# Kernel tuning notes

Hardware: AMD Instinct MI355X
Metric: run time of the kernel (lower is better)

## Reference

```python
import jax, jax.numpy as jnp
from jax import lax

D_MODEL = 2048
BATCH = 2
SEQ = 16384
DEPTH = 4

MLA_HEADS = 6
MLA_Q_RANK = 512
MLA_KV_RANK = 256
MLA_NOPE = 128
MLA_ROPE = 64
MLA_V = 128
GLA_HEADS = 4
GLA_DK = 64
GLA_DV = 128
GLA_GATE_RANK = 16
GLA_TAU = 16.0
GLA_CHUNK = 64
DSWA_GROUPS = ((128, 1), (512, 4), (2048, 16))
DSWA_HEADS_PER_GROUP = 2
DSWA_HEADS = 6
DSWA_HEAD_DIM = 128
D_FF = 128 * ((8 * D_MODEL // 3 + 127) // 128)
ROPE_THETA = 10000.0
ALIBI_MAX_EXP = 8.0
Q_BLOCK = 128
NORM_EPS = 1e-6
NEG_INF = -1e30
IN_SPLITS = (MLA_Q_RANK, MLA_KV_RANK, MLA_ROPE,
             GLA_HEADS * GLA_DK, GLA_HEADS * GLA_DK, GLA_HEADS * GLA_DV, GLA_GATE_RANK, GLA_HEADS * GLA_DV,
             DSWA_HEADS * DSWA_HEAD_DIM, DSWA_HEADS * DSWA_HEAD_DIM, DSWA_HEADS * DSWA_HEAD_DIM,
             D_MODEL, D_MODEL, D_MODEL)
D_IN = sum(IN_SPLITS)


def rms_norm(x, g):
    xf = x.astype(jnp.float32)
    y = xf * lax.rsqrt(jnp.mean(xf * xf, axis=-1, keepdims=True) + NORM_EPS)
    return (y * g.astype(jnp.float32)).astype(x.dtype)


def swiglu(h, w_gate, w_up, w_down):
    return (jax.nn.silu(h @ w_gate) * (h @ w_up)) @ w_down


def split_columns(u):
    idx, acc = [], 0
    for s in IN_SPLITS[:-1]:
        acc += s
        idx.append(acc)
    return jnp.split(u, idx, axis=-1)


def apply_rope(x, positions):
    half = x.shape[-1] // 2
    inv_freq = ROPE_THETA ** (-jnp.arange(half, dtype=jnp.float32) / half)
    ang = positions.astype(jnp.float32)[..., None] * inv_freq
    cos = jnp.cos(ang)[:, :, None, :]
    sin = jnp.sin(ang)[:, :, None, :]
    xf = x.astype(jnp.float32)
    x1, x2 = xf[..., :half], xf[..., half:]
    return jnp.concatenate([x1 * cos - x2 * sin, x1 * sin + x2 * cos], axis=-1).astype(x.dtype)


def causal_dense_attention(q, k, v, scale):
    B, S, H, Dk = q.shape
    Dv = v.shape[-1]
    nb = S // Q_BLOCK
    qb = q.reshape(B, nb, Q_BLOCK, H, Dk).transpose(1, 0, 3, 2, 4)
    kt = k.transpose(0, 2, 1, 3)
    vt = v.transpose(0, 2, 1, 3)
    key_pos = jnp.arange(S)

    def one_block(args):
        i, q_blk = args
        s = jnp.einsum('bhqd,bhkd->bhqk', q_blk, kt, preferred_element_type=jnp.float32) * scale
        q_pos = i * Q_BLOCK + jnp.arange(Q_BLOCK)
        s = jnp.where(key_pos[None, :] <= q_pos[:, None], s, NEG_INF)
        p = jax.nn.softmax(s, axis=-1)
        return jnp.einsum('bhqk,bhkd->bhqd', p.astype(v.dtype), vt)

    out = lax.map(one_block, (jnp.arange(nb), qb))
    return out.transpose(1, 0, 3, 2, 4).reshape(B, S, H, Dv)


def mla_attention(c_q, c_kv, k_rope, positions, g_cq, g_ckv, w_uq, w_ukv, g_q, g_k):
    B, S, _ = c_q.shape
    c_q = rms_norm(c_q, g_cq)
    c_kv = rms_norm(c_kv, g_ckv)
    q = (c_q @ w_uq).reshape(B, S, MLA_HEADS, MLA_NOPE + MLA_ROPE)
    kv = (c_kv @ w_ukv).reshape(B, S, MLA_HEADS, MLA_NOPE + MLA_V)
    k_nope, v = kv[..., :MLA_NOPE], kv[..., MLA_NOPE:]
    k = jnp.concatenate([k_nope, jnp.broadcast_to(k_rope[:, :, None, :], (B, S, MLA_HEADS, MLA_ROPE))], axis=-1)
    q = rms_norm(q, g_q)
    k = rms_norm(k, g_k)
    q = jnp.concatenate([q[..., :MLA_NOPE], apply_rope(q[..., MLA_NOPE:], positions)], axis=-1)
    k = jnp.concatenate([k[..., :MLA_NOPE], apply_rope(k[..., MLA_NOPE:], positions)], axis=-1)
    out = causal_dense_attention(q, k, v, (MLA_NOPE + MLA_ROPE) ** -0.5)
    return out.reshape(B, S, MLA_HEADS * MLA_V)


def gla_mixer(q, k, v, gate_lr, r, w_gate2, b_gate2, g_o):
    B, S, _ = q.shape
    H, DK, DV, C = GLA_HEADS, GLA_DK, GLA_DV, GLA_CHUNK
    n = S // C
    log_a = jax.nn.log_sigmoid((gate_lr @ w_gate2 + b_gate2).astype(jnp.float32)) / GLA_TAU

    def chunks(t, d):
        return t.astype(jnp.float32).reshape(B, n, C, H, d).transpose(1, 0, 3, 2, 4)

    qc = chunks(q, DK) * (DK ** -0.5)
    kc, vc, ac = chunks(k, DK), chunks(v, DV), chunks(log_a, DK)
    causal = jnp.tril(jnp.ones((C, C), dtype=bool))[:, :, None]

    def step(state, inp):
        qi, ki, vi, ai = inp
        b = jnp.cumsum(ai, axis=-2)
        diff = b[:, :, :, None, :] - b[:, :, None, :, :]
        decay = jnp.exp(jnp.where(causal, diff, -jnp.inf))
        attn = jnp.einsum('bhtd,bhsd,bhtsd->bhts', qi, ki, decay)
        o = attn @ vi + jnp.einsum('bhtd,bhde->bhte', qi * jnp.exp(b), state)
        b_end = b[:, :, -1:, :]
        new_state = jnp.exp(b_end[:, :, 0, :])[..., None] * state + jnp.einsum('bhsd,bhse->bhde', ki * jnp.exp(b_end - b), vi)
        return new_state, o

    state0 = jnp.zeros((B, H, DK, DV), jnp.float32)
    _, o = lax.scan(step, state0, (qc, kc, vc, ac))
    o = o.transpose(1, 0, 3, 2, 4).reshape(B, S, H, DV)
    o = rms_norm(o, g_o).reshape(B, S, H * DV)
    return (o * jax.nn.silu(r.astype(jnp.float32))).astype(v.dtype)


def dilated_group_attention(q, k, v, slopes, window, dilation):
    B, S, H, D = q.shape
    w = window // dilation
    nblk = -(-S // window)
    s_pad = nblk * window

    def to_blocks(t):
        t = jnp.pad(t, ((0, 0), (0, s_pad - S), (0, 0), (0, 0)))
        return t.reshape(B, nblk, w, dilation, H, D)

    def with_prev(t):
        prev = jnp.pad(t[:, :-1], ((0, 0), (1, 0), (0, 0), (0, 0), (0, 0), (0, 0)))
        return jnp.concatenate([prev, t], axis=2)

    qb = to_blocks(q)
    kk = with_prev(to_blocks(k))
    vv = with_prev(to_blocks(v))
    scores = jnp.einsum('bnirhd,bnjrhd->bnrhij', qb, kk, preferred_element_type=jnp.float32) * (D ** -0.5)
    i = jnp.arange(w)[:, None]
    j = jnp.arange(2 * w)[None, :]
    steps = w + i - j
    blk = jnp.arange(nblk)[:, None, None]
    valid = (steps >= 0) & (steps <= w) & ((blk > 0) | (j >= w))
    bias = -slopes.astype(jnp.float32)[:, None, None] * (steps * dilation).astype(jnp.float32)
    scores = jnp.where(valid[None, :, None, None], scores + bias[None, None, None], NEG_INF)
    lse = jax.nn.logsumexp(scores, axis=-1)
    probs = jnp.exp(scores - lse[..., None])
    out = jnp.einsum('bnrhij,bnjrhd->bnirhd', probs.astype(v.dtype), vv)
    out = out.reshape(B, s_pad, H, D)[:, :S]
    lse = lse.transpose(0, 1, 4, 2, 3).reshape(B, s_pad, H)[:, :S]
    return out, lse


def dilated_swa_mixer(q, k, v, g_q, g_k):
    B, S, _ = q.shape
    q = rms_norm(q.reshape(B, S, DSWA_HEADS, DSWA_HEAD_DIM), g_q)
    k = rms_norm(k.reshape(B, S, DSWA_HEADS, DSWA_HEAD_DIM), g_k)
    v = v.reshape(B, S, DSWA_HEADS, DSWA_HEAD_DIM)
    slopes = 2.0 ** (-ALIBI_MAX_EXP * jnp.arange(1, DSWA_HEADS + 1, dtype=jnp.float32) / DSWA_HEADS)
    outs, lses = [], []
    for gi, (window, dilation) in enumerate(DSWA_GROUPS):
        sl = slice(gi * DSWA_HEADS_PER_GROUP, (gi + 1) * DSWA_HEADS_PER_GROUP)
        o, l = dilated_group_attention(q[:, :, sl], k[:, :, sl], v[:, :, sl], slopes[sl], window, dilation)
        outs.append(o)
        lses.append(l)
    wts = jax.nn.softmax(jnp.stack(lses, axis=0), axis=0)
    y = jnp.einsum('gbsh,gbshd->bshd', wts.astype(v.dtype), jnp.stack(outs, axis=0))
    return y.reshape(B, S, DSWA_HEADS_PER_GROUP * DSWA_HEAD_DIM)


def setup_inputs(seed: int = 0) -> dict:
    key = jax.random.key(seed)
    ks = jax.random.split(key, 32)

    def w(k, fan_in, fan_out):
        return jax.random.normal(k, (DEPTH, fan_in, fan_out), jnp.float32) * (fan_in ** -0.5)

    def gain(k, n):
        return 1.0 + 0.02 * jax.random.normal(k, (DEPTH, n), jnp.float32)

    x = jax.random.normal(ks[0], (BATCH, SEQ, D_MODEL), jnp.float32)
    offsets = jax.random.randint(ks[1], (BATCH, 1), 0, 4096, dtype=jnp.int32)
    positions = (offsets + jnp.arange(SEQ, dtype=jnp.int32)[None, :]).astype(jnp.int32)
    return {
        'x': x,
        'positions': positions,
        'ffn1_norm': gain(ks[2], D_MODEL),
        'ffn1_w_gate': w(ks[3], D_MODEL, D_FF),
        'ffn1_w_up': w(ks[4], D_MODEL, D_FF),
        'ffn1_w_down': w(ks[5], D_FF, D_MODEL),
        'mix_norm': gain(ks[6], D_MODEL),
        'w_in': w(ks[7], D_MODEL, D_IN),
        'mla_cq_norm': gain(ks[8], MLA_Q_RANK),
        'mla_ckv_norm': gain(ks[9], MLA_KV_RANK),
        'mla_w_uq': w(ks[10], MLA_Q_RANK, MLA_HEADS * (MLA_NOPE + MLA_ROPE)),
        'mla_w_ukv': w(ks[11], MLA_KV_RANK, MLA_HEADS * (MLA_NOPE + MLA_V)),
        'mla_q_norm': gain(ks[12], MLA_NOPE + MLA_ROPE),
        'mla_k_norm': gain(ks[13], MLA_NOPE + MLA_ROPE),
        'gla_w_gate2': w(ks[14], GLA_GATE_RANK, GLA_HEADS * GLA_DK),
        'gla_b_gate2': 0.1 * jax.random.normal(ks[15], (DEPTH, GLA_HEADS * GLA_DK), jnp.float32),
        'gla_o_norm': gain(ks[16], GLA_DV),
        'dswa_q_norm': gain(ks[17], DSWA_HEAD_DIM),
        'dswa_k_norm': gain(ks[18], DSWA_HEAD_DIM),
        'w_branch_a': w(ks[19], MLA_HEADS * MLA_V, D_MODEL),
        'w_branch_b': w(ks[20], GLA_HEADS * GLA_DV, D_MODEL),
        'w_branch_c': w(ks[21], DSWA_HEADS_PER_GROUP * DSWA_HEAD_DIM, D_MODEL),
        'w_out': w(ks[22], D_MODEL, D_MODEL),
        'ffn2_norm': gain(ks[23], D_MODEL),
        'ffn2_w_gate': w(ks[24], D_MODEL, D_FF),
        'ffn2_w_up': w(ks[25], D_MODEL, D_FF),
        'ffn2_w_down': w(ks[26], D_FF, D_MODEL),
    }


def reference(x, positions, ffn1_norm, ffn1_w_gate, ffn1_w_up, ffn1_w_down, mix_norm, w_in,
              mla_cq_norm, mla_ckv_norm, mla_w_uq, mla_w_ukv, mla_q_norm, mla_k_norm,
              gla_w_gate2, gla_b_gate2, gla_o_norm, dswa_q_norm, dswa_k_norm,
              w_branch_a, w_branch_b, w_branch_c, w_out,
              ffn2_norm, ffn2_w_gate, ffn2_w_up, ffn2_w_down):
    for l in range(DEPTH):
        x = x + 0.5 * swiglu(rms_norm(x, ffn1_norm[l]), ffn1_w_gate[l], ffn1_w_up[l], ffn1_w_down[l])
        h = rms_norm(x, mix_norm[l])
        (c_q, c_kv, k_rope, q_b, k_b, v_b, gate_lr, r_b,
         q_c, k_c, v_c, g_a, g_b, g_c) = split_columns(h @ w_in[l])
        y_a = mla_attention(c_q, c_kv, k_rope, positions, mla_cq_norm[l], mla_ckv_norm[l],
                            mla_w_uq[l], mla_w_ukv[l], mla_q_norm[l], mla_k_norm[l])
        y_b = gla_mixer(q_b, k_b, v_b, gate_lr, r_b, gla_w_gate2[l], gla_b_gate2[l], gla_o_norm[l])
        y_c = dilated_swa_mixer(q_c, k_c, v_c, dswa_q_norm[l], dswa_k_norm[l])
        merged = (jax.nn.sigmoid(g_a) * (y_a @ w_branch_a[l])
                  + jax.nn.sigmoid(g_b) * (y_b @ w_branch_b[l])
                  + jax.nn.sigmoid(g_c) * (y_c @ w_branch_c[l]))
        x = x + merged @ w_out[l]
        x = x + 0.5 * swiglu(rms_norm(x, ffn2_norm[l]), ffn2_w_gate[l], ffn2_w_up[l], ffn2_w_down[l])
    return x
```

## Files before the change

kernel.hip:

```cpp
#include <hip/hip_runtime.h>
#include <cstdio>
#include <cstdint>

#ifndef PG8_ASM_STAGE
#define PG8_ASM_STAGE 0
#endif
#ifndef MK_SINGLE
#define MK_SINGLE 1
#endif

__device__ __forceinline__ int lane_id_v() { int x; asm volatile("v_mbcnt_lo_u32_b32 %0, -1, 0\n\tv_mbcnt_hi_u32_b32 %0, -1, %0" : "=v"(x)); return x; }
namespace pg8 {
#define PG8_LAS __attribute__((address_space(3)))
typedef unsigned short bf16_t;
typedef short bf16x8 __attribute__((ext_vector_type(8)));
typedef float f32x4 __attribute__((ext_vector_type(4)));
typedef unsigned u32x4 __attribute__((ext_vector_type(4)));
constexpr int BM = 256, BK = 64, HALF = 128, HTB = HALF * BK * 2  , STAGE_BYTES = 8 * HTB, NXCD = 8, WGM = 8;

__host__ __device__ __forceinline__ int lds_byte(int r, int c) { const int st = (r >> 4) * 2 + (c >> 5), rr = r & 15, cc = c & 31, ob = rr * 64 + cc * 2; return st * 1024 + (ob ^ (((ob >> 9) & 1) << 5)); }
__host__ __device__ __forceinline__ void stage_rc(int b, int& R, int& C) { const int st = b / 1024, sb = b % 1024, swz = sb ^ (((sb >> 9) & 1) << 5); R = (st >> 1) * 16 + swz / 64; C = (st & 1) * 32 + (swz % 64) / 2; }
__host__ __device__ __forceinline__ int perm32(int rho) { const int n = rho >> 4, i = rho & 15; return 8 * (i >> 2) + 4 * n + (i & 3); }

struct Unit { int pm, pn; };
struct Gemm { const bf16_t* A; const bf16_t* Bt; int M, N, K, lda; };

struct StaticOrder {
    int nM, nN, nwg, G, c;
    __host__ __device__ void init(int M, int N, int G_, int c_) { nM = M / BM; nN = N / BM; nwg = nM * nN; G = G_; c = c_; }
    __host__ __device__ bool next(int i, Unit& u) const {
        const long L = (long)i * G + c; if (L >= nwg) return false;
        int wgid = (int)L; { const int q = nwg / NXCD, r = nwg % NXCD, xcd = wgid % NXCD, off = wgid / NXCD; wgid = (xcd < r ? xcd * (q + 1) : r * (q + 1) + (xcd - r) * q) + off; }
        const int nig = WGM * nN, gid = wgid / nig, fm = gid * WGM, gsz = (nM - fm) < WGM ? (nM - fm) : WGM;
        u.pm = fm + ((wgid % nig) % gsz); u.pn = (wgid % nig) / gsz; return true;
    }
    __device__ __forceinline__ void a_ready(const Unit&) const {}
    __device__ __forceinline__ void done(const Unit&) const {}
};
__device__ __forceinline__ unsigned cvt_pk_bf16(float lo, float hi) { unsigned r; asm volatile("v_cvt_pk_bf16_f32 %0, %1, %2" : "=v"(r) : "v"(lo), "v"(hi)); return r; }

template <class Epi, class Sched, bool ALIGN_EPI = false, bool SP2 = false>
__device__ __forceinline__ void gemm_phase(PG8_LAS unsigned char* lds, const Gemm g, const Sched& S, const Epi& E, const int wv) {
    int tid_ = wv * 64 + lane_id_v(); asm volatile("" : "+v"(tid_));
    const int tid = tid_, wid = __builtin_amdgcn_readfirstlane(tid >> 6), lane = tid & 63, wr = wid >> 2, wc = wid & 3, fr = lane & 15, fq = lane >> 4;
    const int K = g.K, nt = K / BK;
    unsigned voffA[2], voffB[2];
#pragma unroll
    for (int i = 0; i < 2; ++i) { int R, C; stage_rc(tid * 16 + i * 8192, R, C); const int Rb = Epi::PERM ? ((R & ~31) + perm32(R & 31)) : R;
        voffA[i] = (unsigned)(R * g.lda + C) * 2u; voffB[i] = (unsigned)(Rb * K + C) * 2u; }
    const size_t kstep = (size_t)(BK * 2);
    const size_t hstep = (size_t)HALF * K * 2, hstepA = (size_t)HALF * g.lda * 2;
    const size_t tstep = 2 * hstep, tstepA = 2 * hstepA;
    const unsigned ldsw = (unsigned)wid * 1024u;
    const int aoff = lds_byte(wr * 64 + fr, fq * 8), boff = lds_byte(wc * 32 + fr, fq * 8);
#define PG8_SA(b, h) (((b) * 2 + (h)) * HTB)
#define PG8_SB(b, h) ((4 + (b) * 2 + (h)) * HTB)
#if PG8_ASM_STAGE
#define PG8_STAGE(bufoff, gbase, voff) do { const unsigned m0a_ = (unsigned)(size_t)(lds + (bufoff)) + ldsw; const char* gb_ = (const char*)(gbase); \
        asm volatile("s_mov_b32 m0, %2\n\ts_nop 0\n\tglobal_load_lds_dwordx4 %0, %1" :: "v"((voff)[0]), "s"(gb_), "s"(m0a_) : "memory", "m0"); \
        asm volatile("s_add_i32 m0, %2, 0x2000\n\ts_nop 0\n\tglobal_load_lds_dwordx4 %0, %1" :: "v"((voff)[1]), "s"(gb_), "s"(m0a_) : "memory", "m0", "scc"); } while (0)
#else
#define PG8_STAGE(bufoff, gbase, voff) do { _Pragma("unroll") for (int _i = 0; _i < 2; ++_i) \
        __builtin_amdgcn_global_load_lds((const unsigned*)((const char*)(gbase) + (voff)[_i]), (PG8_LAS unsigned*)(lds + (bufoff) + ldsw + _i * 8192), 16, 0, 0); } while (0)
#endif
#define PG8_LDA(dst, b, h) do { _Pragma("unroll") for (int m = 0; m < 4; ++m) _Pragma("unroll") for (int k = 0; k < 2; ++k) dst[m][k] = *(const PG8_LAS bf16x8*)(lds + PG8_SA(b, h) + aoff + m * 2048 + k * 1024); } while (0)
#define PG8_LDB(dst, b, h) do { _Pragma("unroll") for (int n = 0; n < 2; ++n) _Pragma("unroll") for (int k = 0; k < 2; ++k) dst[n][k] = *(const PG8_LAS bf16x8*)(lds + PG8_SB(b, h) + boff + n * 2048 + k * 1024); } while (0)
#define PG8_MMA(ai, bj, At, Bt) do { __builtin_amdgcn_s_setprio(1); _Pragma("unroll") for (int m = 0; m < 4; ++m) _Pragma("unroll") for (int n = 0; n < 2; ++n) _Pragma("unroll") for (int k = 0; k < 2; ++k) \
        acc[ai][bj][m][n] = __builtin_amdgcn_mfma_f32_16x16x32_bf16(Bt[n][k], At[m][k], acc[ai][bj][m][n], 0, 0, 0); __builtin_amdgcn_s_setprio(0); } while (0)
#define PG8_WAIT_V(n) asm volatile("s_waitcnt vmcnt(" #n ")" ::: "memory")
#define PG8_WAIT_L(n) asm volatile("s_waitcnt lgkmcnt(" #n ")" ::: "memory")
#define PG8_BAR __builtin_amdgcn_s_barrier()
#define PG8_SCHED __builtin_amdgcn_sched_barrier(0)
    Unit cur, nxt; int ui = 0;
    if (!S.next(0, cur)) return;
    f32x4 acc[2][2][4][2];
#pragma unroll
    for (int a = 0; a < 2; ++a)
#pragma unroll
        for (int b = 0; b < 2; ++b)
#pragma unroll
            for (int m = 0; m < 4; ++m)
#pragma unroll
                for (int n = 0; n < 2; ++n) acc[a][b][m][n] = (f32x4){0.f, 0.f, 0.f, 0.f};
    bf16x8 At[4][2], B0[2][2], B1[2][2];
    const char* cA = (const char*)g.A + (size_t)cur.pm * tstepA; const char* cB = (const char*)g.Bt + (size_t)cur.pn * tstep;
    S.a_ready(cur);
    if constexpr (SP2) {
        PG8_STAGE(PG8_SB(0, 0), cB, voffB); PG8_STAGE(PG8_SB(0, 1), cB + hstep, voffB); PG8_STAGE(PG8_SA(0, 0), cA, voffA); PG8_STAGE(PG8_SA(0, 1), cA + hstepA, voffA);
        if (wr == 1) PG8_BAR;
        PG8_WAIT_V(2); PG8_BAR;
        PG8_STAGE(PG8_SB(1, 0), cB + kstep, voffB); PG8_STAGE(PG8_SA(1, 0), cA + kstep, voffA); PG8_STAGE(PG8_SB(1, 1), cB + hstep + kstep, voffB);
        PG8_WAIT_V(6); PG8_BAR;
    } else {
        PG8_STAGE(PG8_SB(0, 0), cB, voffB); PG8_STAGE(PG8_SA(0, 0), cA, voffA); PG8_STAGE(PG8_SB(0, 1), cB + hstep, voffB); PG8_STAGE(PG8_SA(0, 1), cA + hstepA, voffA);
        if (wr == 1) PG8_BAR;
        PG8_WAIT_V(4); PG8_BAR;
        PG8_STAGE(PG8_SB(1, 0), cB + kstep, voffB); PG8_STAGE(PG8_SA(1, 0), cA + kstep, voffA); PG8_STAGE(PG8_SB(1, 1), cB + hstep + kstep, voffB);
        PG8_WAIT_V(6); PG8_BAR;
    }
    for (;;) {
        const bool has_next = S.next(ui + 1, nxt);
        const char* nA = has_next ? (const char*)g.A + (size_t)nxt.pm * tstepA : cA; const char* nB = has_next ? (const char*)g.Bt + (size_t)nxt.pn * tstep : cB;
        for (int t = 0; t < nt; t += 2) {
            const bool last = (t == nt - 2);
            const char* a1 = cA + (size_t)(t + 1) * kstep;
            const char* a2 = last ? nA : cA + (size_t)(t + 2) * kstep; const char* b2 = last ? nB : cB + (size_t)(t + 2) * kstep;
            const char* a3 = a2 + kstep; const char* b3 = b2 + kstep;
            if (last && has_next) S.a_ready(nxt);
            if constexpr (SP2) {
            PG8_LDB(B0, 0, 0); PG8_LDB(B1, 0, 1); PG8_SCHED; PG8_LDA(At, 0, 0); PG8_STAGE(PG8_SA(1, 1), a1 + hstepA, voffA);
            PG8_WAIT_V(8); PG8_WAIT_L(0); PG8_BAR; PG8_MMA(0, 0, At, B0); PG8_MMA(0, 1, At, B1); PG8_BAR; PG8_SCHED;
            PG8_LDA(At, 0, 1); PG8_STAGE(PG8_SB(0, 0), b2, voffB); PG8_STAGE(PG8_SB(0, 1), b2 + hstep, voffB); PG8_STAGE(PG8_SA(0, 0), a2, voffA);
            PG8_WAIT_V(8); PG8_WAIT_L(0); PG8_BAR; PG8_MMA(1, 0, At, B0); PG8_MMA(1, 1, At, B1); PG8_BAR; PG8_SCHED;
            PG8_LDB(B0, 1, 0); PG8_LDB(B1, 1, 1); PG8_SCHED; PG8_LDA(At, 1, 0); PG8_STAGE(PG8_SA(0, 1), a2 + hstepA, voffA);
            PG8_WAIT_V(8); PG8_WAIT_L(0); PG8_BAR; PG8_MMA(0, 0, At, B0); PG8_MMA(0, 1, At, B1); PG8_BAR; PG8_SCHED;
            PG8_LDA(At, 1, 1); PG8_STAGE(PG8_SB(1, 0), b3, voffB); PG8_STAGE(PG8_SB(1, 1), b3 + hstep, voffB); PG8_STAGE(PG8_SA(1, 0), a3, voffA);
            PG8_WAIT_V(8); PG8_WAIT_L(0); PG8_BAR; PG8_MMA(1, 0, At, B0); PG8_MMA(1, 1, At, B1); PG8_BAR; PG8_SCHED;
            } else {
            PG8_LDB(B0, 0, 0); PG8_SCHED; PG8_LDA(At, 0, 0); PG8_STAGE(PG8_SA(1, 1), a1 + hstepA, voffA);
            PG8_WAIT_L(8); PG8_BAR; PG8_WAIT_L(0); PG8_MMA(0, 0, At, B0); PG8_BAR; PG8_SCHED;
            PG8_LDB(B1, 0, 1); PG8_STAGE(PG8_SB(0, 0), b2, voffB);
            PG8_BAR; PG8_WAIT_L(0); PG8_MMA(0, 1, At, B1); PG8_BAR;
            PG8_LDA(At, 0, 1); PG8_STAGE(PG8_SA(0, 0), a2, voffA);
            PG8_BAR; PG8_WAIT_L(0); PG8_MMA(1, 0, At, B0); PG8_BAR; PG8_SCHED;
            PG8_STAGE(PG8_SB(0, 1), b2 + hstep, voffB);
            PG8_WAIT_V(6); PG8_BAR; PG8_MMA(1, 1, At, B1); PG8_BAR;
            PG8_LDB(B0, 1, 0); PG8_SCHED; PG8_LDA(At, 1, 0); PG8_STAGE(PG8_SA(0, 1), a2 + hstepA, voffA);
            PG8_WAIT_L(8); PG8_BAR; PG8_WAIT_L(0); PG8_MMA(0, 0, At, B0); PG8_BAR; PG8_SCHED;
            PG8_LDB(B1, 1, 1); PG8_STAGE(PG8_SB(1, 0), b3, voffB);
            PG8_BAR; PG8_WAIT_L(0); PG8_MMA(0, 1, At, B1); PG8_BAR;
            PG8_LDA(At, 1, 1); PG8_STAGE(PG8_SA(1, 0), a3, voffA);
            PG8_BAR; PG8_WAIT_L(0); PG8_MMA(1, 0, At, B0); PG8_BAR; PG8_SCHED;
            PG8_STAGE(PG8_SB(1, 1), b3 + hstep, voffB);
            PG8_WAIT_V(6); PG8_BAR; PG8_MMA(1, 1, At, B1); PG8_BAR;
            }
        }
        if constexpr (ALIGN_EPI) { if (wr == 0) PG8_BAR; }
        if constexpr (!Epi::AFTER_DRAIN) { const int ln_ = lane_id_v(); E(acc, cur, wr, wc, ln_ & 15, ln_ >> 4); S.done(cur); }
        if (!has_next) break;
#pragma unroll
        for (int a = 0; a < 2; ++a)
#pragma unroll
            for (int b = 0; b < 2; ++b)
#pragma unroll
                for (int m = 0; m < 4; ++m)
#pragma unroll
                    for (int n = 0; n < 2; ++n) acc[a][b][m][n] = (f32x4){0.f, 0.f, 0.f, 0.f};
        cur = nxt; cA = nA; cB = nB; ++ui;
        if constexpr (ALIGN_EPI) { if (wr == 1) PG8_BAR; }
    }
    PG8_WAIT_V(0);
    if constexpr (!ALIGN_EPI) { if (wr == 0) PG8_BAR; }
    PG8_BAR;
    if constexpr (Epi::AFTER_DRAIN) { E.fused(acc, cur, wr, wc, fr, fq, lds, wid, lane); S.done(cur); }
#undef PG8_SA
#undef PG8_SB
#undef PG8_STAGE
#undef PG8_LDA
#undef PG8_LDB
#undef PG8_MMA
#undef PG8_WAIT_V
#undef PG8_WAIT_L
#undef PG8_BAR
#undef PG8_SCHED
}

constexpr float NORM_EPS = 1e-6f;
__device__ __forceinline__ float row_rstd(const float* ssq, int row, int fq) {
    const f32x4 a = *(const f32x4*)(ssq + (size_t)row * 32 + fq * 8), b = *(const f32x4*)(ssq + (size_t)row * 32 + fq * 8 + 4);
    float s = ((a[0] + a[1]) + (a[2] + a[3])) + ((b[0] + b[1]) + (b[2] + b[3]));
    s += __shfl_xor(s, 16); s += __shfl_xor(s, 32);
    return rsqrtf(s * (1.0f / 2048.0f) + NORM_EPS);
}
__device__ __forceinline__ float fsigmoid(float x) { return __builtin_amdgcn_rcpf(1.0f + __expf(-x)); }
__device__ __forceinline__ u32x4 pack8(const f32x4 v0, const f32x4 v1) { u32x4 w; w.x = cvt_pk_bf16(v0[0], v0[1]); w.y = cvt_pk_bf16(v0[2], v0[3]); w.z = cvt_pk_bf16(v1[0], v1[1]); w.w = cvt_pk_bf16(v1[2], v1[3]); return w; }
__device__ __forceinline__ void unpack8(const u32x4 w, f32x4& v0, f32x4& v1) {
    v0[0] = __uint_as_float(w.x << 16); v0[1] = __uint_as_float(w.x & 0xffff0000u); v0[2] = __uint_as_float(w.y << 16); v0[3] = __uint_as_float(w.y & 0xffff0000u);
    v1[0] = __uint_as_float(w.z << 16); v1[1] = __uint_as_float(w.z & 0xffff0000u); v1[2] = __uint_as_float(w.w << 16); v1[3] = __uint_as_float(w.w & 0xffff0000u); }

struct EpiSwiGLU {
    static constexpr bool PERM = true, AFTER_DRAIN = false;
    const float* ssq; bf16_t* H; int ldh;
    __device__ __forceinline__ void operator()(const f32x4 (&acc)[2][2][4][2], const Unit& u, int wr, int wc, int fr, int fq) const {
        const int row0 = u.pm * BM + wr * 64 + fr, col0 = u.pn * HALF + wc * 32 + 8 * fq;
        float rs[2][4];
#pragma unroll
        for (int ai = 0; ai < 2; ++ai)
#pragma unroll
            for (int m = 0; m < 4; ++m) rs[ai][m] = row_rstd(ssq, row0 + ai * HALF + m * 16, fq);
#pragma unroll
        for (int ai = 0; ai < 2; ++ai)
#pragma unroll
            for (int m = 0; m < 4; ++m) { const int row = row0 + ai * HALF + m * 16; const float r = rs[ai][m];
                f32x4 h0, h1;
#pragma unroll
                for (int j = 0; j < 4; ++j) { const float g0 = acc[ai][0][m][0][j] * r, g1 = acc[ai][0][m][1][j] * r;
                    h0[j] = g0 * fsigmoid(g0) * (acc[ai][1][m][0][j] * r); h1[j] = g1 * fsigmoid(g1) * (acc[ai][1][m][1][j] * r); }
                *(u32x4*)(H + (size_t)row * ldh + col0) = pack8(h0, h1); }
    }
};
struct EpiResid {
    static constexpr bool PERM = true, AFTER_DRAIN = false;
    const float* base; float* out; bf16_t* xb; float* ssq; float alpha;
    __device__ __forceinline__ void operator()(const f32x4 (&acc)[2][2][4][2], const Unit& u, int wr, int wc, int fr, int fq) const {
        const int row0 = u.pm * BM + wr * 64 + fr, col0 = u.pn * BM + wc * 32 + 8 * fq;
#pragma unroll
        for (int ai = 0; ai < 2; ++ai) {
            f32x4 bv[4][2][2];
#pragma unroll
            for (int m = 0; m < 4; ++m)
#pragma unroll
                for (int bj = 0; bj < 2; ++bj) { const size_t off = (size_t)(row0 + ai * HALF + m * 16) * 2048 + col0 + bj * HALF;
                    bv[m][bj][0] = *(const f32x4*)(base + off); bv[m][bj][1] = *(const f32x4*)(base + off + 4); }
#pragma unroll
            for (int m = 0; m < 4; ++m) { const int row = row0 + ai * HALF + m * 16; float ss = 0.f;
#pragma unroll
                for (int bj = 0; bj < 2; ++bj) { const size_t off = (size_t)row * 2048 + col0 + bj * HALF;
                    const f32x4 v0 = bv[m][bj][0] + acc[ai][bj][m][0] * alpha, v1 = bv[m][bj][1] + acc[ai][bj][m][1] * alpha;
                    *(f32x4*)(out + off) = v0; *(f32x4*)(out + off + 4) = v1;
                    ss += ((v0[0] * v0[0] + v0[1] * v0[1]) + (v0[2] * v0[2] + v0[3] * v0[3])) + ((v1[0] * v1[0] + v1[1] * v1[1]) + (v1[2] * v1[2] + v1[3] * v1[3]));
                    *(u32x4*)(xb + off) = pack8(v0, v1); }
                ss += __shfl_xor(ss, 16); ss += __shfl_xor(ss, 32);
                if (fq == 0) ssq[(size_t)row * 32 + u.pn * 4 + wc] = ss; }
            asm volatile("" ::: "memory"); }
    }
};
struct EpiWin {
    static constexpr bool PERM = true, AFTER_DRAIN = false;
    const float* ssq; bf16_t* u1; bf16_t* u2; int ld1, ld2;
    __device__ __forceinline__ void operator()(const f32x4 (&acc)[2][2][4][2], const Unit& u, int wr, int wc, int fr, int fq) const {
        const int row0 = u.pm * BM + wr * 64 + fr; const int mode = u.pn < 17 ? 0 : (u.pn < 19 ? 1 : 2);
        bf16_t* dst = mode == 2 ? u2 : u1; const int ld = mode == 2 ? ld2 : ld1; const int col0 = (mode == 2 ? (u.pn - 19) : u.pn) * BM + wc * 32 + 8 * fq;
        float rsv[2][4];
#pragma unroll
        for (int ai = 0; ai < 2; ++ai)
#pragma unroll
            for (int m = 0; m < 4; ++m) rsv[ai][m] = row_rstd(ssq, row0 + ai * HALF + m * 16, fq);
#pragma unroll
        for (int ai = 0; ai < 2; ++ai)
#pragma unroll
            for (int m = 0; m < 4; ++m) { const int row = row0 + ai * HALF + m * 16; const float rs = rsv[ai][m];
#pragma unroll
                for (int bj = 0; bj < 2; ++bj) { f32x4 v0 = acc[ai][bj][m][0] * rs, v1 = acc[ai][bj][m][1] * rs;
                    if (mode == 1) {
#pragma unroll
                        for (int j = 0; j < 4; ++j) { v0[j] = v0[j] * fsigmoid(v0[j]); v1[j] = v1[j] * fsigmoid(v1[j]); } }
                    else if (mode == 2) {
#pragma unroll
                        for (int j = 0; j < 4; ++j) { v0[j] = fsigmoid(v0[j]); v1[j] = fsigmoid(v1[j]); } }
                    *(u32x4*)(dst + (size_t)row * ld + col0 + bj * HALF) = pack8(v0, v1); } }
    }
};
struct EpiBf16 {
    static constexpr bool PERM = true, AFTER_DRAIN = false;
    bf16_t* O; int ldc;
    __device__ __forceinline__ void operator()(const f32x4 (&acc)[2][2][4][2], const Unit& u, int wr, int wc, int fr, int fq) const {
        const int row0 = u.pm * BM + wr * 64 + fr, col0 = u.pn * BM + wc * 32 + 8 * fq;
#pragma unroll
        for (int ai = 0; ai < 2; ++ai)
#pragma unroll
            for (int m = 0; m < 4; ++m) { bf16_t* rowp = O + (size_t)(row0 + ai * HALF + m * 16) * ldc + col0;
#pragma unroll
                for (int bj = 0; bj < 2; ++bj) *(u32x4*)(rowp + bj * HALF) = pack8(acc[ai][bj][m][0], acc[ai][bj][m][1]); }
    }
};
struct EpiF32 {
    static constexpr bool PERM = false, AFTER_DRAIN = false;
    float* C; int ldc;
    __device__ __forceinline__ void operator()(const f32x4 (&acc)[2][2][4][2], const Unit& u, int wr, int wc, int fr, int fq) const {
        const int row0 = u.pm * BM + wr * 64 + fr, col0 = u.pn * BM + wc * 32 + 4 * fq;
#pragma unroll
        for (int ai = 0; ai < 2; ++ai)
#pragma unroll
            for (int m = 0; m < 4; ++m) { float* rowp = C + (size_t)(row0 + ai * HALF + m * 16) * ldc + col0;
#pragma unroll
                for (int bj = 0; bj < 2; ++bj)
#pragma unroll
                    for (int n = 0; n < 2; ++n) *(f32x4*)(rowp + bj * HALF + n * 16) = acc[ai][bj][m][n]; }
    }
};
template <int MODE> struct EpiMerge {
    static constexpr bool PERM = true, AFTER_DRAIN = false;
    const bf16_t* gate; int ldg; float* m32; bf16_t* mb;
    __device__ __forceinline__ void operator()(const f32x4 (&acc)[2][2][4][2], const Unit& u, int wr, int wc, int fr, int fq) const {
        const int row0 = u.pm * BM + wr * 64 + fr, col0 = u.pn * BM + wc * 32 + 8 * fq;
#pragma unroll
        for (int ai = 0; ai < 2; ++ai)
#pragma unroll
            for (int mp = 0; mp < 2; ++mp) {
                u32x4 gw[2][2]; f32x4 mv[2][2][2];
#pragma unroll
                for (int mi = 0; mi < 2; ++mi)
#pragma unroll
                    for (int bj = 0; bj < 2; ++bj) { const int row = row0 + ai * HALF + (2 * mp + mi) * 16, col = col0 + bj * HALF; const size_t off = (size_t)row * 2048 + col;
                        gw[mi][bj] = *(const u32x4*)(gate + (size_t)row * ldg + col);
                        if (MODE >= 1) { mv[mi][bj][0] = *(const f32x4*)(m32 + off); mv[mi][bj][1] = *(const f32x4*)(m32 + off + 4); } }
#pragma unroll
                for (int mi = 0; mi < 2; ++mi)
#pragma unroll
                    for (int bj = 0; bj < 2; ++bj) { const int m = 2 * mp + mi; const int row = row0 + ai * HALF + m * 16, col = col0 + bj * HALF; const size_t off = (size_t)row * 2048 + col;
                        f32x4 g0, g1; unpack8(gw[mi][bj], g0, g1);
                        f32x4 v0 = g0 * acc[ai][bj][m][0], v1 = g1 * acc[ai][bj][m][1];
                        if (MODE >= 1) { v0 += mv[mi][bj][0]; v1 += mv[mi][bj][1]; }
                        if (MODE <= 1) { *(f32x4*)(m32 + off) = v0; *(f32x4*)(m32 + off + 4) = v1; }
                        else *(u32x4*)(mb + off) = pack8(v0, v1); }
                asm volatile("" ::: "memory"); }
    }
};
}

#define GAS __attribute__((address_space(1)))
#define LAS __attribute__((address_space(3)))
typedef unsigned short bf16_t;
typedef short bf16x8 __attribute__((ext_vector_type(8)));
typedef short s16x4 __attribute__((ext_vector_type(4)));
typedef float f32x4 __attribute__((ext_vector_type(4)));
typedef float f32x16 __attribute__((ext_vector_type(16)));
typedef unsigned u32x4 __attribute__((ext_vector_type(4)));
typedef unsigned u32x2 __attribute__((ext_vector_type(2)));
#define LDS_WAIT() asm volatile("s_waitcnt lgkmcnt(0)" ::: "memory")
#define VM_WAIT() asm volatile("s_waitcnt vmcnt(0)" ::: "memory")
#define SBAR() __builtin_amdgcn_sched_barrier(0)
__device__ __forceinline__ unsigned f2bf(float f) { unsigned u = __builtin_bit_cast(unsigned, f); return (u + 0x7fffu + ((u >> 16) & 1u)) >> 16; }
__device__ __forceinline__ float bf2f(bf16_t b) { return __uint_as_float(((unsigned)b) << 16); }
__device__ __forceinline__ unsigned pk2(float lo, float hi) { return f2bf(lo) | (f2bf(hi) << 16); }
__device__ __forceinline__ float wave_sum(float v) {
#pragma unroll
    for (int o = 1; o < 64; o <<= 1) v += __shfl_xor(v, o);
    return v;
}

constexpr int NB = 2, SEQ = 16384, MTOK = NB * SEQ, DM = 2048, FF = 5504, DEPTH = 4;
constexpr int NGU = 2 * FF, NIN = 11008, U1W = 4864, U2W = 6144;
constexpr int C_CQ = 0, C_CKV = 512, C_QB = 768, C_KB = 1024, C_VB = 1280, C_QC = 1792, C_KC = 2560, C_VC = 3328, C_KROPE = 4096, C_GLR = 4160, C_RB = 4352;
constexpr int QRAW_LD = 1280, KVRAW_LD = 1536;
constexpr float EPS = 1e-6f, LOG2E = 1.4426950408889634f, LN2 = 0.6931471805599453f;
constexpr float QS_MLA = 0.07216878364870322f * LOG2E;
constexpr float QS_DSWA = 0.08838834764831845f * LOG2E;

namespace att {
constexpr int SHM_V = 64 * 128 * 2;
constexpr int K_OFF = 2 * SHM_V;
template <int DQK> struct Geo { static constexpr int KP = DQK * 2 + 16, SHM_K = 64 * KP, NCH = DQK / 8, NKST = (64 * NCH) / 512, WS_OFF = K_OFF + 2 * SHM_K; };
__device__ __forceinline__ int v_st(int k, int c) { const int kk = (k & ~0xC) | ((k & 4) << 1) | ((k & 8) >> 1); return ((kk >> 3) * 4 + (c >> 5)) * 512 + ((kk & 7) * 32 + (c & 31)) * 2; }
__device__ __forceinline__ int v_rd_base(int lane) { return ((lane & 3) << 3) | (((lane >> 2) & 3) << 6) | (((lane >> 4) & 1) << 5) | (((lane >> 5) & 1) << 8); }
constexpr int v_rd_off(int d0, int ks, int half) { return d0 * 512 + ks * 4096 + half * 2048; }
__device__ __forceinline__ int crow(int r, int hi) { return (r & 3) + 8 * (r >> 2) + 4 * hi; }
__device__ __forceinline__ unsigned cvtpk(float lo, float hi) { unsigned r; asm volatile("v_cvt_pk_bf16_f32 %0, %1, %2" : "=v"(r) : "v"(lo), "v"(hi)); return r; }

__device__ __forceinline__ void pv_tile(f32x16* o, int vb, bf16x8 pa0, bf16x8 pa1, bf16x8 pa2, bf16x8 pa3) {
#define TRRD(dst, off) asm volatile("ds_read_b64_tr_b16 %0, %1 offset:%2" : "=&v"(dst) : "v"(vb), "i"(off) : "memory")
#define PV_D0(d0) do { s16x4 l0, l1, l2, l3, h0, h1, h2, h3; constexpr int b_ = v_rd_off(d0, 0, 0); \
        TRRD(l0, b_); TRRD(h0, b_ + 2048); TRRD(l1, b_ + 4096); TRRD(h1, b_ + 6144); TRRD(l2, b_ + 8192); TRRD(h2, b_ + 10240); TRRD(l3, b_ + 12288); TRRD(h3, b_ + 14336); \
        asm volatile("s_waitcnt lgkmcnt(0)" ::: "memory"); SBAR(); \
        o[d0] = __builtin_amdgcn_mfma_f32_32x32x16_bf16(pa0, (bf16x8){l0[0], l0[1], l0[2], l0[3], h0[0], h0[1], h0[2], h0[3]}, o[d0], 0, 0, 0); \
        o[d0] = __builtin_amdgcn_mfma_f32_32x32x16_bf16(pa1, (bf16x8){l1[0], l1[1], l1[2], l1[3], h1[0], h1[1], h1[2], h1[3]}, o[d0], 0, 0, 0); \
        o[d0] = __builtin_amdgcn_mfma_f32_32x32x16_bf16(pa2, (bf16x8){l2[0], l2[1], l2[2], l2[3], h2[0], h2[1], h2[2], h2[3]}, o[d0], 0, 0, 0); \
        o[d0] = __builtin_amdgcn_mfma_f32_32x32x16_bf16(pa3, (bf16x8){l3[0], l3[1], l3[2], l3[3], h3[0], h3[1], h3[2], h3[3]}, o[d0], 0, 0, 0); } while (0)
    PV_D0(0); PV_D0(1); PV_D0(2); PV_D0(3);
#undef PV_D0
#undef TRRD
}

struct AUnit { const bf16_t* Q; const bf16_t* K; const bf16_t* V; bf16_t* O; float* lse; size_t qpitch, kpitch, vpitch, opitch, lsepitch; int q0, j_lo, j_hi; float bias_c; };

template <int DQK, int MODE>
__device__ __forceinline__ void attn_unit(LAS unsigned char* lds, const AUnit& u, const int wv) {
    using G = Geo<DQK>;
    int tid_ = wv * 64 + lane_id_v(); asm volatile("" : "+v"(tid_));
    const int tid = tid_, wid = __builtin_amdgcn_readfirstlane(tid >> 6), lane = tid & 63, r32 = lane & 31, hi = lane >> 5;
    LAS unsigned char* V_lds = lds; LAS unsigned char* K_lds = lds + K_OFF;
    LAS float* wsl = (LAS float*)(lds + G::WS_OFF) + wid * 64; LAS float* li_l = wsl; LAS float* al_l = wsl + 32;
    bf16x8 qr[DQK / 16];
    { const bf16_t* qrow = u.Q + (size_t)(wid * 32 + r32) * u.qpitch + hi * 8;
#pragma unroll
      for (int d0 = 0; d0 < DQK / 16; ++d0) qr[d0] = *(const bf16x8*)(qrow + d0 * 16); }
    float m_reg = -1e30f, l_reg = 0.f; f32x16 o[4] = {};
    bf16x8 stk[G::NKST], stv0, stv1;
    const int sr = tid >> 4, sc = (tid & 15) * 8, vst0 = v_st(sr, sc), vst1 = v_st(32 + sr, sc);
    const int vb0 = (int)(size_t)V_lds + v_rd_base(lane);
    const int qlo = u.q0 + wid * 32, qj = qlo + r32;
#define ST_LOAD(t) do { const int k0_ = (t) * 64; _Pragma("unroll") for (int i_ = 0; i_ < G::NKST; ++i_) { const int cid_ = tid + 512 * i_, row_ = cid_ / G::NCH, ch_ = cid_ % G::NCH; \
            stk[i_] = *(const bf16x8*)(u.K + (size_t)(k0_ + row_) * u.kpitch + ch_ * 8); } \
        stv0 = *(const bf16x8*)(u.V + (size_t)(k0_ + sr) * u.vpitch + sc); stv1 = *(const bf16x8*)(u.V + (size_t)(k0_ + 32 + sr) * u.vpitch + sc); } while (0)
#define ST_WRITE(bf) do { _Pragma("unroll") for (int i_ = 0; i_ < G::NKST; ++i_) { const int cid_ = tid + 512 * i_, row_ = cid_ / G::NCH, ch_ = cid_ % G::NCH; \
            *(LAS bf16x8*)(K_lds + (bf) * G::SHM_K + row_ * G::KP + ch_ * 16) = stk[i_]; } \
        *(LAS bf16x8*)(V_lds + (bf) * SHM_V + vst0) = stv0; *(LAS bf16x8*)(V_lds + (bf) * SHM_V + vst1) = stv1; } while (0)
    ST_LOAD(u.j_lo);
    for (int t = u.j_lo; t < u.j_hi; ++t) {
        const int buf = (t - u.j_lo) & 1;
        VM_WAIT(); ST_WRITE(buf);
        __syncthreads();
        if (t + 1 < u.j_hi) ST_LOAD(t + 1);
        f32x16 p0 = {}, p1 = {};
        { const LAS unsigned char* kb = K_lds + buf * G::SHM_K + r32 * G::KP + hi * 16;
#pragma unroll
          for (int d0 = 0; d0 < DQK / 16; ++d0) { const bf16x8 b0 = *(const LAS bf16x8*)(kb + d0 * 32), b1 = *(const LAS bf16x8*)(kb + 32 * G::KP + d0 * 32);
              p0 = __builtin_amdgcn_mfma_f32_32x32x16_bf16(b0, qr[d0], p0, 0, 0, 0);
              p1 = __builtin_amdgcn_mfma_f32_32x32x16_bf16(b1, qr[d0], p1, 0, 0, 0); } }
        const float NEG = -__builtin_inff(); const int kb0 = t * 64;
        if (MODE == 0) {
            if (kb0 + 63 > qlo) {
#pragma unroll
                for (int r = 0; r < 16; ++r) { const int key = kb0 + (r & 3) + 8 * (r >> 2) + 4 * hi; if (key > qj) p0[r] = NEG; if (key + 32 > qj) p1[r] = NEG; } }
        } else {
#pragma unroll
            for (int r = 0; r < 16; ++r) { const int dist = qj - (kb0 + (r & 3) + 8 * (r >> 2) + 4 * hi), dist2 = dist - 32;
                p0[r] = ((unsigned)dist <= 128u) ? p0[r] - u.bias_c * (float)dist : NEG;
                p1[r] = ((unsigned)dist2 <= 128u) ? p1[r] - u.bias_c * (float)dist2 : NEG; }
        }
        float pmax = p0[0];
#pragma unroll
        for (int r = 1; r < 16; ++r) pmax = fmaxf(pmax, p0[r]);
#pragma unroll
        for (int r = 0; r < 16; ++r) pmax = fmaxf(pmax, p1[r]);
        { auto rr = __builtin_amdgcn_permlane32_swap(__float_as_uint(pmax), __float_as_uint(pmax), false, false); pmax = fmaxf(__uint_as_float(rr[0]), __uint_as_float(rr[1])); }
        const float mn = fmaxf(m_reg, pmax); const float alpha = __builtin_amdgcn_exp2f(m_reg - mn); m_reg = mn;
#pragma unroll
        for (int r = 0; r < 16; ++r) { p0[r] = __builtin_amdgcn_exp2f(p0[r] - mn); p1[r] = __builtin_amdgcn_exp2f(p1[r] - mn); }
        float ps = 0.f;
#pragma unroll
        for (int r = 0; r < 16; ++r) ps += p0[r] + p1[r];
        { auto rr = __builtin_amdgcn_permlane32_swap(__float_as_uint(ps), __float_as_uint(ps), false, false); ps = __uint_as_float(rr[0]) + __uint_as_float(rr[1]); }
        l_reg = l_reg * alpha + ps;
        bf16x8 pa0, pa1, pa2, pa3;
#define PK4(P, B_, OUT) do { unsigned a0 = cvtpk(P[B_ + 0], P[B_ + 1]), a1 = cvtpk(P[B_ + 2], P[B_ + 3]); unsigned b0 = cvtpk(P[B_ + 4], P[B_ + 5]), b1 = cvtpk(P[B_ + 6], P[B_ + 7]); \
        auto r0 = __builtin_amdgcn_permlane32_swap(a0, b0, false, false); auto r1 = __builtin_amdgcn_permlane32_swap(a1, b1, false, false); \
        u32x4 w = {r0[0], r1[0], r0[1], r1[1]}; OUT = *reinterpret_cast<bf16x8*>(&w); } while (0)
        PK4(p0, 0, pa0); PK4(p0, 8, pa1); PK4(p1, 0, pa2); PK4(p1, 8, pa3);
#undef PK4
        if (__any(alpha < 1.f)) { if (hi == 0) al_l[r32] = alpha; LDS_WAIT();
#pragma unroll
            for (int r = 0; r < 16; ++r) { const float a = al_l[(r & 3) + 8 * (r >> 2) + 4 * hi];
#pragma unroll
                for (int d = 0; d < 4; ++d) o[d][r] *= a; } }
        pv_tile(o, vb0 + buf * SHM_V, pa0, pa1, pa2, pa3);
    }
    if (hi == 0) li_l[r32] = l_reg; LDS_WAIT();
    float rli[16];
#pragma unroll
    for (int r = 0; r < 16; ++r) rli[r] = __builtin_amdgcn_rcpf(li_l[(r & 3) + 8 * (r >> 2) + 4 * hi]);
    bf16_t* Ow = u.O + (size_t)(wid * 32) * u.opitch;
#pragma unroll
    for (int r = 0; r < 16; ++r) { const int orow = (r & 3) + 8 * (r >> 2) + 4 * hi;
#pragma unroll
        for (int d0 = 0; d0 < 4; ++d0) { const float v = o[d0][r] * rli[r]; const float vn = __shfl_xor(v, 1);
            if ((r32 & 1) == 0) *(unsigned*)(Ow + (size_t)orow * u.opitch + d0 * 32 + r32) = cvtpk(v, vn); } }
    if (MODE == 1) { if (hi == 0) u.lse[(size_t)(wid * 32 + r32) * u.lsepitch] = (m_reg + __log2f(l_reg)) * LN2; }
    __syncthreads();
#undef ST_LOAD
#undef ST_WRITE
}
}

constexpr size_t al256(size_t x) { return (x + 255) & ~(size_t)255; }
constexpr size_t WS_CTL = 0, CTL_BYTES = 1u << 20;
constexpr size_t WS_ROPE = WS_CTL + CTL_BYTES;
constexpr size_t WS_SSQ = WS_ROPE + al256((size_t)MTOK * 64 * 4);
constexpr size_t WS_XB = WS_SSQ + al256((size_t)MTOK * 32 * 4);
constexpr size_t WS_W = WS_XB + al256((size_t)MTOK * DM * 2);
constexpr size_t W_GU1 = 0, W_D1 = W_GU1 + (size_t)NGU * DM, W_IN = W_D1 + (size_t)DM * FF, W_UQ = W_IN + (size_t)NIN * DM, W_UKV = W_UQ + (size_t)1280 * 512,
                 W_A = W_UKV + (size_t)1536 * 256, W_B = W_A + (size_t)DM * 768, W_C = W_B + (size_t)DM * 512, W_OUT = W_C + (size_t)DM * 256, W_GU2 = W_OUT + (size_t)DM * DM,
                 W_D2 = W_GU2 + (size_t)NGU * DM, W_END = W_D2 + (size_t)DM * FF;
constexpr size_t WS_R1 = WS_W + al256(W_END * 2);
constexpr size_t WS_R2 = WS_R1 + al256((size_t)MTOK * U2W * 2);
constexpr size_t WS_QKV = WS_R2 + al256((size_t)MTOK * U1W * 2);
constexpr size_t QKV_Q = 0, QKV_K = (size_t)NB * 6 * SEQ * 192 * 2, QKV_V = 2 * QKV_K, QKV_END = QKV_V + (size_t)NB * 6 * SEQ * 128 * 2;
constexpr size_t WS_R3 = WS_QKV + al256(QKV_END);
constexpr size_t R3_QRAW = 0, R3_KVRAW = (size_t)MTOK * QRAW_LD * 2, R3_RAW_END = R3_KVRAW + (size_t)MTOK * KVRAW_LD * 2;
constexpr size_t R3_YA = 0, R3_YB = R3_YA + (size_t)MTOK * 768 * 2, R3_YC = R3_YB + (size_t)MTOK * 512 * 2, R3_DO = R3_YC + (size_t)MTOK * 256 * 2, R3_LSE = R3_DO + (size_t)MTOK * 768 * 2;
constexpr size_t R3_END = (R3_LSE + (size_t)MTOK * 6 * 4) > R3_RAW_END ? (R3_LSE + (size_t)MTOK * 6 * 4) : R3_RAW_END;
constexpr size_t WS_GLA = WS_R3 + al256(R3_END);
constexpr size_t GLA_DS = 0, GLA_BC = (size_t)2048 * 8192 * 4, GLA_DEC = GLA_BC + (size_t)MTOK * 256 * 4, GLA_END = GLA_DEC + (size_t)2048 * 64 * 4;
constexpr size_t WS_END = WS_GLA + al256(GLA_END);
constexpr int CW_BAR = 1024;
constexpr int CW_QUEUE = 16384;

constexpr int RING_BYTES = 131072, LDSCTL_OFF = RING_BYTES, LDS_BYTES = 147456;
constexpr int NWAVES = 8, NTHR = 512;

#define XB_TMO      128
#define XB_XCNT(j)  (256  + 64 * (j))
#define XB_XSUB(j)  (1280 + 64 * (j))
#define XB_XGEN(j)  (2304 + 64 * (j))
#define XB_TOP      3328
#define XB_TOPGEN   3392
#define XCD_BAR_WORDS 3456
#define XB_SPIN_CAP (1u << 20)
__device__ __forceinline__ unsigned xb_ld(unsigned* p)              { return __hip_atomic_load(p, __ATOMIC_RELAXED, __HIP_MEMORY_SCOPE_AGENT); }
__device__ __forceinline__ unsigned xb_add(unsigned* p, unsigned v) { return __hip_atomic_fetch_add(p, v, __ATOMIC_RELAXED, __HIP_MEMORY_SCOPE_AGENT); }
__device__ __forceinline__ unsigned xb_xcc_id() { return (unsigned)__builtin_amdgcn_s_getreg((3 << 11) | 20) & 0xFu; }
#define XB_SPIN(cond, bar) do { unsigned _sp = 0; while (cond) { __builtin_amdgcn_s_sleep(1); \
    if ((++_sp & 255u) == 0u) { if (xb_ld(&(bar)[XB_TMO])) break; if (_sp > XB_SPIN_CAP) { atomicAdd(&(bar)[XB_TMO], 1u); break; } } } } while (0)
struct XcdBarrier { unsigned* bar; unsigned x; volatile LAS unsigned* st; int wv; };
__device__ __forceinline__ bool xb_thread0(int wv) { return wv == 0 && lane_id_v() == 0; }
__device__ __forceinline__ XcdBarrier xcd_barrier_post(unsigned* bar, volatile LAS unsigned* st, int wv) {
    XcdBarrier b; b.bar = bar; b.x = xb_xcc_id(); b.st = st; b.wv = wv;
    if (xb_thread0(wv)) (void)xb_add(&bar[XB_XCNT(b.x)], 1u);
    return b;
}
__device__ __forceinline__ void xcd_barrier_complete(unsigned* bar, unsigned x, unsigned& nloc, unsigned& nx) {
    const unsigned G = gridDim.x * gridDim.y * gridDim.z;
    unsigned sum, cnt, mine, sp = 0u;
    for (;;) {
        sum = 0u; cnt = 0u; mine = 0u;
#pragma unroll
        for (unsigned j = 0; j < 16; ++j) { const unsigned c = xb_ld(&bar[XB_XCNT(j)]); sum += c; cnt += (c > 0u) ? 1u : 0u; mine = (j == x) ? c : mine; }
        if (sum == G) break;
        __builtin_amdgcn_s_sleep(1);
        if ((++sp & 255u) == 0u) { if (xb_ld(&bar[XB_TMO])) break; if (sp > XB_SPIN_CAP) { atomicAdd(&bar[XB_TMO], 1u); break; } }
    }
    nloc = mine > 0u ? mine : 1u; nx = cnt > 0u ? cnt : 1u;
}
template <bool FIRST> __device__ __forceinline__ void xcd_barrier(const XcdBarrier& b) {
    asm volatile("s_waitcnt vmcnt(0)" ::: "memory");
    __syncthreads();
    if (xb_thread0(b.wv)) {
        unsigned* bar = b.bar;
        __builtin_amdgcn_s_waitcnt(0);
        unsigned nloc = b.st[0], nx = b.st[1];
        if (FIRST) { xcd_barrier_complete(bar, b.x, nloc, nx); b.st[0] = nloc; b.st[1] = nx; }
        const unsigned old = xb_add(&bar[XB_XSUB(b.x)], 1u);
        const unsigned gen = old / nloc;
        if (old + 1u == (gen + 1u) * nloc) {
            __builtin_amdgcn_fence(__ATOMIC_RELEASE, "agent");
            asm volatile("s_waitcnt vmcnt(0)" ::: "memory");
            const unsigned og = xb_add(&bar[XB_TOP], 1u);
            const unsigned tg = og / nx;
            if (og + 1u == (tg + 1u) * nx) xb_add(&bar[XB_TOPGEN], 1u);
            else XB_SPIN(xb_ld(&bar[XB_TOPGEN]) == tg, bar);
            __builtin_amdgcn_fence(__ATOMIC_ACQUIRE, "agent");
            xb_add(&bar[XB_XGEN(b.x)], 1u);
            asm volatile("s_waitcnt vmcnt(0)" ::: "memory");
        } else {
            XB_SPIN(xb_ld(&bar[XB_XGEN(b.x)]) == gen, bar);
            __builtin_amdgcn_fence(__ATOMIC_ACQUIRE, "agent");
            asm volatile("s_waitcnt vmcnt(0)" ::: "memory");
        }
    }
    __syncthreads();
}

struct Args { const float* in[27]; float* out; unsigned char* ws; int ph_lo, ph_hi, qsel, pad; };
struct Ctx { unsigned char* ws; volatile LAS unsigned long long* ptab;
    __device__ __forceinline__ const float* in(int i) const { const unsigned long long v = ptab[i];
        const unsigned lo = __builtin_amdgcn_readfirstlane((unsigned)v), hi = __builtin_amdgcn_readfirstlane((unsigned)(v >> 32)); return (const float*)(((unsigned long long)hi << 32) | lo); } };
enum { I_X = 0, I_POS, I_F1N, I_F1G, I_F1U, I_F1D, I_MIXN, I_WIN, I_CQN, I_CKVN, I_WUQ, I_WUKV, I_QN, I_KN, I_WG2, I_BG2, I_ON, I_DQN, I_DKN, I_WA, I_WB, I_WC, I_WOUT, I_F2N, I_F2G, I_F2U, I_F2D };

__device__ __forceinline__ int win_map(int n) {
    if (n < 768) return n;
    if (n < 1024) return 832 + (n - 768);
    if (n < 1280) return 1088 + (n - 1024);
    if (n < 1792) return 1344 + (n - 1280);
    if (n < 2560) return 2384 + (n - 1792);
    if (n < 3328) return 3152 + (n - 2560);
    if (n < 4096) return 3920 + (n - 3328);
    if (n < 4160) return 768 + (n - 4096);
    if (n < 4176) return 1856 + (n - 4160);
    if (n < 4352) return -1;
    if (n < 4864) return 1872 + (n - 4352);
    return 4688 + (n - 4864);
}
struct WMat { const float* src; const float* src2; const float* gain; bf16_t* dst; int K, Nsrc, Ndst, kind; };
__device__ __forceinline__ void wconv_item(const WMat& w, int item, LAS float* scr, int lane) {
    const int nblk = w.Ndst / 32, kb = item / nblk, nb = item % nblk, k0 = 64 * kb, n0 = 32 * nb;
    const int cq = lane & 7, kr = lane >> 3, nn = n0 + 4 * cq;
    const float* sp = w.src; int scol = nn; bool valid = true;
    if (w.kind == 1) { const int tile = nn >> 8; int wi = nn & 255; if (wi >= 128) { sp = w.src2; wi -= 128; } scol = tile * 128 + wi; }
    else if (w.kind == 2) { scol = win_map(nn); valid = scol >= 0; }
    else valid = nn < w.Nsrc;
    if (!valid) scol = 0;
    f32x4 v[8]; float g[8];
#pragma unroll
    for (int i = 0; i < 8; ++i) { const int kk = 8 * i + kr; v[i] = *(const f32x4*)(sp + (size_t)(k0 + kk) * w.Nsrc + scol); g[i] = w.gain ? w.gain[k0 + kk] : 1.f; }
#pragma unroll
    for (int i = 0; i < 8; ++i) { const int kk = 8 * i + kr; LAS float* d = scr + kk * 33 + 4 * cq; const float gg = valid ? g[i] : 0.f;
        d[0] = v[i][0] * gg; d[1] = v[i][1] * gg; d[2] = v[i][2] * gg; d[3] = v[i][3] * gg; }
    LDS_WAIT(); asm volatile("" ::: "memory");
    const int c = lane & 7;
#pragma unroll
    for (int j = 0; j < 4; ++j) { const int n = (lane >> 3) + 8 * j; const LAS float* s = scr + (8 * c) * 33 + n;
        u32x4 o; o.x = pk2(s[0 * 33], s[1 * 33]); o.y = pk2(s[2 * 33], s[3 * 33]); o.z = pk2(s[4 * 33], s[5 * 33]); o.w = pk2(s[6 * 33], s[7 * 33]);
        *(u32x4*)(w.dst + (size_t)(n0 + n) * w.K + k0 + 8 * c) = o; }
    LDS_WAIT(); asm volatile("" ::: "memory");
}
constexpr int wc_items(int K, int Ndst) { return (K / 64) * (Ndst / 32); }
constexpr int WI_GU = wc_items(DM, NGU), WI_D = wc_items(FF, DM), WI_IN = wc_items(DM, NIN), WI_UQ = wc_items(512, 1280), WI_UKV = wc_items(256, 1536),
              WI_A = wc_items(768, DM), WI_B = wc_items(512, DM), WI_C = wc_items(256, DM), WI_OUT = wc_items(DM, DM);
constexpr int WI_TOTAL = 2 * WI_GU + 2 * WI_D + WI_IN + WI_UQ + WI_UKV + WI_A + WI_B + WI_C + WI_OUT;

__device__ __forceinline__ void phase_wconv(const Ctx& a, int l, LAS unsigned char* lds, int gw, int NGW, int wave, int lane) {
    LAS float* scr = (LAS float*)(lds + wave * 16384);
    bf16_t* W = (bf16_t*)(a.ws + WS_W);
    const size_t oFF = (size_t)l * DM * FF;
    for (int it = gw; it < WI_TOTAL; it += NGW) {
        int r = it; WMat w;
        if (r < WI_GU) { w = WMat{a.in(I_F1G) + oFF, a.in(I_F1U) + oFF, a.in(I_F1N) + (size_t)l * DM, W + W_GU1, DM, FF, NGU, 1}; }
        else if ((r -= WI_GU) < WI_GU) { w = WMat{a.in(I_F2G) + oFF, a.in(I_F2U) + oFF, a.in(I_F2N) + (size_t)l * DM, W + W_GU2, DM, FF, NGU, 1}; }
        else if ((r -= WI_GU) < WI_IN) { w = WMat{a.in(I_WIN) + (size_t)l * DM * 10832, nullptr, a.in(I_MIXN) + (size_t)l * DM, W + W_IN, DM, 10832, NIN, 2}; }
        else if ((r -= WI_IN) < WI_D) { w = WMat{a.in(I_F1D) + oFF, nullptr, nullptr, W + W_D1, FF, DM, DM, 0}; }
        else if ((r -= WI_D) < WI_D) { w = WMat{a.in(I_F2D) + oFF, nullptr, nullptr, W + W_D2, FF, DM, DM, 0}; }
        else if ((r -= WI_D) < WI_OUT) { w = WMat{a.in(I_WOUT) + (size_t)l * DM * DM, nullptr, nullptr, W + W_OUT, DM, DM, DM, 0}; }
        else if ((r -= WI_OUT) < WI_A) { w = WMat{a.in(I_WA) + (size_t)l * 768 * DM, nullptr, nullptr, W + W_A, 768, DM, DM, 0}; }
        else if ((r -= WI_A) < WI_B) { w = WMat{a.in(I_WB) + (size_t)l * 512 * DM, nullptr, nullptr, W + W_B, 512, DM, DM, 0}; }
        else if ((r -= WI_B) < WI_C) { w = WMat{a.in(I_WC) + (size_t)l * 256 * DM, nullptr, nullptr, W + W_C, 256, DM, DM, 0}; }
        else if ((r -= WI_C) < WI_UQ) { w = WMat{a.in(I_WUQ) + (size_t)l * 512 * 1152, nullptr, a.in(I_CQN) + (size_t)l * 512, W + W_UQ, 512, 1152, 1280, 0}; }
        else { r -= WI_UQ; w = WMat{a.in(I_WUKV) + (size_t)l * 256 * 1536, nullptr, a.in(I_CKVN) + (size_t)l * 256, W + W_UKV, 256, 1536, 1536, 0}; }
        wconv_item(w, r, scr, lane);
    }
}

__device__ __forceinline__ void phase_prologue(const Ctx& a, int gw, int NGW, int lane) {
    const int* pos = (const int*)a.in(I_POS);
    float* ropec = (float*)(a.ws + WS_ROPE); float* ropes = ropec + (size_t)MTOK * 32;
    const int i = lane & 31; const float invf = exp2f(-(float)i * 0.41524101186092029f);
    for (int p = gw; p < MTOK / 2; p += NGW) { const int tok = 2 * p + (lane >> 5); const float ang = (float)pos[tok] * invf; float sn, cs; sincosf(ang, &sn, &cs);
        ropec[(size_t)tok * 32 + i] = cs; ropes[(size_t)tok * 32 + i] = sn; }
    const float* x = a.in(I_X); bf16_t* xb = (bf16_t*)(a.ws + WS_XB); float* ssq = (float*)(a.ws + WS_SSQ);
    for (int m = gw; m < MTOK; m += NGW) { const f32x4* xr = (const f32x4*)(x + (size_t)m * DM) + lane; u32x2* o8 = (u32x2*)(xb + (size_t)m * DM) + lane; float s = 0.f;
#pragma unroll
        for (int j = 0; j < 8; ++j) { const f32x4 v = xr[64 * j]; s += (v[0] * v[0] + v[1] * v[1]) + (v[2] * v[2] + v[3] * v[3]); u32x2 w; w.x = pk2(v[0], v[1]); w.y = pk2(v[2], v[3]); o8[64 * j] = w; }
        s += __shfl_xor(s, 1); if ((lane & 1) == 0) ssq[(size_t)m * 32 + (lane >> 1)] = s; }
}

template <int CTRL> __device__ __forceinline__ float dppf(float x) { return __builtin_bit_cast(float, __builtin_amdgcn_mov_dpp(__builtin_bit_cast(int, x), CTRL, 0xf, 0xf, true)); }
__device__ __forceinline__ float row16_sum(float x) { x += dppf<0xB1>(x); x += dppf<0x4E>(x); x += dppf<0x141>(x); x += dppf<0x128>(x); return x; }
__device__ __forceinline__ void unpk4(const u32x2 w, float (&f)[4]) { f[0] = __uint_as_float(w.x << 16); f[1] = __uint_as_float(w.x & 0xffff0000u); f[2] = __uint_as_float(w.y << 16); f[3] = __uint_as_float(w.y & 0xffff0000u); }
__device__ __forceinline__ void unpk8(const u32x4 w, float (&f)[8]) { f[0] = __uint_as_float(w.x << 16); f[1] = __uint_as_float(w.x & 0xffff0000u); f[2] = __uint_as_float(w.y << 16); f[3] = __uint_as_float(w.y & 0xffff0000u);
    f[4] = __uint_as_float(w.z << 16); f[5] = __uint_as_float(w.z & 0xffff0000u); f[6] = __uint_as_float(w.w << 16); f[7] = __uint_as_float(w.w & 0xffff0000u); }
__device__ __forceinline__ float ssq8(const u32x4 w) { float f[8]; unpk8(w, f); return ((f[0] * f[0] + f[1] * f[1]) + (f[2] * f[2] + f[3] * f[3])) + ((f[4] * f[4] + f[5] * f[5]) + (f[6] * f[6] + f[7] * f[7])); }
__device__ __forceinline__ void rope4(float (&x)[4], const f32x4 cs, const f32x4 sn, bool first) {
#pragma unroll
    for (int e = 0; e < 4; ++e) { const float xp = dppf<0x128>(x[e]); x[e] = first ? x[e] * cs[e] - xp * sn[e] : xp * sn[e] + x[e] * cs[e]; }
}
__device__ __forceinline__ void phase_prep(const Ctx& a, int l, int gw, int NGW, int lane, bool do_dswa) {
    bf16_t* u1 = (bf16_t*)(a.ws + WS_R2);
    const bf16_t* qraw = (const bf16_t*)(a.ws + WS_R3 + R3_QRAW); const bf16_t* kvraw = (const bf16_t*)(a.ws + WS_R3 + R3_KVRAW);
    const float* ropec = (const float*)(a.ws + WS_ROPE); const float* ropes = ropec + (size_t)MTOK * 32;
    bf16_t* Qo = (bf16_t*)(a.ws + WS_QKV + QKV_Q); bf16_t* Ko = (bf16_t*)(a.ws + WS_QKV + QKV_K); bf16_t* Vo = (bf16_t*)(a.ws + WS_QKV + QKV_V);
    const int t = lane & 15, g4 = lane >> 4; const bool first = t < 8;
    const float* gq = a.in(I_QN) + (size_t)l * 192; const float* gk = a.in(I_KN) + (size_t)l * 192;
    const f32x4 gq0 = *(const f32x4*)(gq + 4 * t), gq1 = *(const f32x4*)(gq + 64 + 4 * t), gq2 = *(const f32x4*)(gq + 128 + 4 * t);
    const f32x4 gka = *(const f32x4*)(gk + 8 * t), gkb = *(const f32x4*)(gk + 8 * t + 4), gkr = *(const f32x4*)(gk + 128 + 4 * t);
    const float* dq = a.in(I_DQN) + (size_t)l * 128; const float* dk = a.in(I_DKN) + (size_t)l * 128;
    const f32x4 dqa = *(const f32x4*)(dq + 8 * t), dqb = *(const f32x4*)(dq + 8 * t + 4), dka = *(const f32x4*)(dk + 8 * t), dkb = *(const f32x4*)(dk + 8 * t + 4);
    for (int qd = gw; qd < MTOK / 4; qd += NGW) {
        const int row = 4 * qd + g4; bf16_t* ur = u1 + (size_t)row * U1W; const int b = row / SEQ, s = row % SEQ;
        float q = 0.f;
#pragma unroll
        for (int j = 0; j < 4; ++j) q += ssq8(*(const u32x4*)(ur + C_CQ + 8 * t + 128 * j));
        const float rstd_cq = rsqrtf(row16_sum(q) * (1.f / 512.f) + EPS);
        q = ssq8(*(const u32x4*)(ur + C_CKV + 8 * t)) + ssq8(*(const u32x4*)(ur + C_CKV + 128 + 8 * t));
        const float rstd_ckv = rsqrtf(row16_sum(q) * (1.f / 256.f) + EPS);
        float kr[4]; unpk4(*(const u32x2*)(ur + C_KROPE + 4 * t), kr);
        const float ssq_kr = row16_sum((kr[0] * kr[0] + kr[1] * kr[1]) + (kr[2] * kr[2] + kr[3] * kr[3]));
        const f32x4 cs = *(const f32x4*)(ropec + (size_t)row * 32 + 4 * (t & 7)), sn = *(const f32x4*)(ropes + (size_t)row * 32 + 4 * (t & 7));
#pragma unroll 2
        for (int h = 0; h < 6; ++h) {
            const bf16_t* qp = qraw + (size_t)row * QRAW_LD + h * 192 + 4 * t;
            float x0[4], x1[4], x2[4]; unpk4(*(const u32x2*)qp, x0); unpk4(*(const u32x2*)(qp + 64), x1); unpk4(*(const u32x2*)(qp + 128), x2);
            float ss = 0.f;
#pragma unroll
            for (int e = 0; e < 4; ++e) { x0[e] *= rstd_cq; x1[e] *= rstd_cq; x2[e] *= rstd_cq; ss += x0[e] * x0[e] + x1[e] * x1[e] + x2[e] * x2[e]; }
            const float rq = rsqrtf(row16_sum(ss) * (1.f / 192.f) + EPS);
#pragma unroll
            for (int e = 0; e < 4; ++e) { x0[e] *= rq * gq0[e]; x1[e] *= rq * gq1[e]; x2[e] *= rq * gq2[e]; }
            rope4(x2, cs, sn, first);
            bf16_t* qo = Qo + ((size_t)((b * 6 + h) * SEQ + s)) * 192 + 4 * t;
            { u32x2 w; w.x = pk2(x0[0] * QS_MLA, x0[1] * QS_MLA); w.y = pk2(x0[2] * QS_MLA, x0[3] * QS_MLA); *(u32x2*)qo = w;
              w.x = pk2(x1[0] * QS_MLA, x1[1] * QS_MLA); w.y = pk2(x1[2] * QS_MLA, x1[3] * QS_MLA); *(u32x2*)(qo + 64) = w;
              w.x = pk2(x2[0] * QS_MLA, x2[1] * QS_MLA); w.y = pk2(x2[2] * QS_MLA, x2[3] * QS_MLA); *(u32x2*)(qo + 128) = w; }
            const bf16_t* kp = kvraw + (size_t)row * KVRAW_LD + h * 256 + 8 * t;
            float kn[8], vv[8]; unpk8(*(const u32x4*)kp, kn); unpk8(*(const u32x4*)(kp + 128), vv);
            ss = 0.f;
#pragma unroll
            for (int e = 0; e < 8; ++e) { kn[e] *= rstd_ckv; vv[e] *= rstd_ckv; ss += kn[e] * kn[e]; }
            const float rk = rsqrtf((row16_sum(ss) + ssq_kr) * (1.f / 192.f) + EPS);
            float kx[4];
#pragma unroll
            for (int e = 0; e < 4; ++e) { kn[e] *= rk * gka[e]; kn[4 + e] *= rk * gkb[e]; kx[e] = kr[e] * rk * gkr[e]; }
            rope4(kx, cs, sn, first);
            bf16_t* ko = Ko + ((size_t)((b * 6 + h) * SEQ + s)) * 192;
            { u32x4 w; w.x = pk2(kn[0], kn[1]); w.y = pk2(kn[2], kn[3]); w.z = pk2(kn[4], kn[5]); w.w = pk2(kn[6], kn[7]); *(u32x4*)(ko + 8 * t) = w;
              u32x2 w2; w2.x = pk2(kx[0], kx[1]); w2.y = pk2(kx[2], kx[3]); *(u32x2*)(ko + 128 + 4 * t) = w2;
              w.x = pk2(vv[0], vv[1]); w.y = pk2(vv[2], vv[3]); w.z = pk2(vv[4], vv[5]); w.w = pk2(vv[6], vv[7]);
              *(u32x4*)(Vo + ((size_t)((b * 6 + h) * SEQ + s)) * 128 + 8 * t) = w; }
        }
        if (do_dswa)
#pragma unroll 2
        for (int h = 0; h < 6; ++h) {
            u32x4* qp = (u32x4*)(ur + C_QC + h * 128 + 8 * t); u32x4* kp = (u32x4*)(ur + C_KC + h * 128 + 8 * t);
            float qv[8], kv[8]; unpk8(*qp, qv); unpk8(*kp, kv);
            float sq = 0.f, sk = 0.f;
#pragma unroll
            for (int e = 0; e < 8; ++e) { sq += qv[e] * qv[e]; sk += kv[e] * kv[e]; }
            const float rq = rsqrtf(row16_sum(sq) * (1.f / 128.f) + EPS) * QS_DSWA, rk = rsqrtf(row16_sum(sk) * (1.f / 128.f) + EPS);
            u32x4 w; w.x = pk2(qv[0] * rq * dqa[0], qv[1] * rq * dqa[1]); w.y = pk2(qv[2] * rq * dqa[2], qv[3] * rq * dqa[3]); w.z = pk2(qv[4] * rq * dqb[0], qv[5] * rq * dqb[1]); w.w = pk2(qv[6] * rq * dqb[2], qv[7] * rq * dqb[3]); *qp = w;
            w.x = pk2(kv[0] * rk * dka[0], kv[1] * rk * dka[1]); w.y = pk2(kv[2] * rk * dka[2], kv[3] * rk * dka[3]); w.z = pk2(kv[4] * rk * dkb[0], kv[5] * rk * dkb[1]); w.w = pk2(kv[6] * rk * dkb[2], kv[7] * rk * dkb[3]); *kp = w;
        }
    }
}

__device__ __forceinline__ float logsigmoidf_(float z) { return fminf(z, 0.f) - log1pf(expf(-fabsf(z))); }
__device__ __forceinline__ int crow32(int r, int hi) { return (r & 3) + 8 * (r >> 2) + 4 * hi; }
__device__ __forceinline__ void gla_local(const Ctx& a, int l, LAS unsigned char* lds, int G, int bid, const int wv) {
    int tid_ = wv * 64 + lane_id_v(); asm volatile("" : "+v"(tid_));
    const int tid = tid_, wid = __builtin_amdgcn_readfirstlane(tid >> 6), lane = tid & 63, l32 = lane & 31, hi = lane >> 5;
    LAS float* kd = (LAS float*)lds; LAS float* vv = (LAS float*)(lds + 16640); LAS float* tot = (LAS float*)(lds + 16640 + 32768);
    const bf16_t* u1 = (const bf16_t*)(a.ws + WS_R2);
    float* dS = (float*)(a.ws + WS_GLA + GLA_DS); float* bcum = (float*)(a.ws + WS_GLA + GLA_BC); float* dec = (float*)(a.ws + WS_GLA + GLA_DEC);
    const float* w2 = a.in(I_WG2) + (size_t)l * 16 * 256; const float* b2 = a.in(I_BG2) + (size_t)l * 256;
    const int d = lane, tg = wid;
    for (int ci = bid; ci < 2048; ci += G) {
        const int bh = ci >> 8, c = ci & 255, b = bh >> 2, h = bh & 3, row0 = b * SEQ + 64 * c;
        float w2c[16];
#pragma unroll
        for (int j = 0; j < 16; ++j) w2c[j] = w2[j * 256 + h * 64 + d];
        const float bias = b2[h * 64 + d];
        float bcv[8]; float run = 0.f;
#pragma unroll
        for (int i = 0; i < 8; ++i) { const int t = tg * 8 + i; const bf16_t* gl = u1 + (size_t)(row0 + t) * U1W + C_GLR;
            const bf16x8 g0 = *(const bf16x8*)gl, g1 = *(const bf16x8*)(gl + 8); float z = bias;
#pragma unroll
            for (int j = 0; j < 8; ++j) { z += bf2f((bf16_t)g0[j]) * w2c[j]; z += bf2f((bf16_t)g1[j]) * w2c[8 + j]; }
            run += logsigmoidf_(z) * (1.f / 16.f); bcv[i] = run; }
        tot[tg * 64 + d] = run;
        { const int t = tid >> 3, c0 = (tid & 7) * 16; const bf16_t* vp = u1 + (size_t)(row0 + t) * U1W + C_VB + h * 128 + c0;
          const bf16x8 v0 = *(const bf16x8*)vp, v1 = *(const bf16x8*)(vp + 8);
#pragma unroll
          for (int j = 0; j < 8; ++j) { vv[t * 128 + c0 + j] = bf2f((bf16_t)v0[j]); vv[t * 128 + c0 + 8 + j] = bf2f((bf16_t)v1[j]); } }
        __syncthreads();
        float off = 0.f, bend = 0.f;
#pragma unroll
        for (int g = 0; g < 8; ++g) { const float x = tot[g * 64 + d]; bend += x; if (g < tg) off += x; }
#pragma unroll
        for (int i = 0; i < 8; ++i) { const int t = tg * 8 + i; const float bc = bcv[i] + off;
            bcum[(size_t)(row0 + t) * 256 + h * 64 + d] = bc;
            const float kk = bf2f(u1[(size_t)(row0 + t) * U1W + C_KB + h * 64 + d]);
            kd[t * 65 + d] = kk * expf(bend - bc); }
        if (tg == 0) dec[(size_t)ci * 64 + d] = expf(bend);
        __syncthreads();
        { const int di = wid >> 2, ei = wid & 3; f32x16 acc = {};
#pragma unroll 8
          for (int s0 = 0; s0 < 64; s0 += 2) { const float av = kd[(s0 + hi) * 65 + 32 * di + l32], bv = vv[(s0 + hi) * 128 + 32 * ei + l32];
              acc = __builtin_amdgcn_mfma_f32_32x32x2f32(av, bv, acc, 0, 0, 0); }
          float* dst = dS + (size_t)ci * 8192;
#pragma unroll
          for (int r = 0; r < 16; ++r) dst[(32 * di + crow32(r, hi)) * 128 + 32 * ei + l32] = acc[r]; }
        __syncthreads();
    }
}
__device__ __forceinline__ void gla_scan(const Ctx& a, int bid, const int wv) {
    float* dS = (float*)(a.ws + WS_GLA + GLA_DS); const float* dec = (const float*)(a.ws + WS_GLA + GLA_DEC);
    int tid_ = wv * 64 + lane_id_v(); asm volatile("" : "+v"(tid_));
    const int gid = bid * NTHR + tid_, bh = gid >> 13, de = gid & 8191, d = de >> 7;
    float st = 0.f; float* p = dS + (size_t)bh * 256 * 8192 + de; const float* dc = dec + (size_t)bh * 256 * 64 + d;
    for (int c = 0; c < 256; c += 8) { float x[8], g[8];
#pragma unroll
        for (int i = 0; i < 8; ++i) { x[i] = p[(size_t)(c + i) * 8192]; g[i] = dc[(c + i) * 64]; }
#pragma unroll
        for (int i = 0; i < 8; ++i) { p[(size_t)(c + i) * 8192] = st; st = g[i] * st + x[i]; } }
}
__device__ __forceinline__ void gla_out(const Ctx& a, int l, LAS unsigned char* lds, int G, int bid, const int wv) {
    int tid_ = wv * 64 + lane_id_v(); asm volatile("" : "+v"(tid_));
    const int tid = tid_, wid = __builtin_amdgcn_readfirstlane(tid >> 6), lane = tid & 63, l32 = lane & 31, hi = lane >> 5;
    LAS float* qe = (LAS float*)lds; LAS float* ke = (LAS float*)(lds + 16640); LAS float* At = (LAS float*)(lds + 33280);
    LAS float* vv = (LAS float*)(lds + 49920); LAS float* Sp = (LAS float*)(lds + 82688);
    const bf16_t* u1 = (const bf16_t*)(a.ws + WS_R2);
    const float* dS = (const float*)(a.ws + WS_GLA + GLA_DS); const float* bcum = (const float*)(a.ws + WS_GLA + GLA_BC);
    bf16_t* yb = (bf16_t*)(a.ws + WS_R3 + R3_YB); const float* go = a.in(I_ON) + (size_t)l * 128;
    for (int ci = bid; ci < 2048; ci += G) {
        const int bh = ci >> 8, c = ci & 255, b = bh >> 2, h = bh & 3, row0 = b * SEQ + 64 * c;
        { const int d = lane, tg = wid;
#pragma unroll
          for (int i = 0; i < 8; ++i) { const int t = tg * 8 + i; const float bc = bcum[(size_t)(row0 + t) * 256 + h * 64 + d];
              const float q = bf2f(u1[(size_t)(row0 + t) * U1W + C_QB + h * 64 + d]), k = bf2f(u1[(size_t)(row0 + t) * U1W + C_KB + h * 64 + d]);
              qe[t * 65 + d] = q * 0.125f * expf(bc); ke[t * 65 + d] = k * expf(-bc); } }
        { const int t = tid >> 3, c0 = (tid & 7) * 16; const bf16_t* vp = u1 + (size_t)(row0 + t) * U1W + C_VB + h * 128 + c0;
          const bf16x8 v0 = *(const bf16x8*)vp, v1 = *(const bf16x8*)(vp + 8);
#pragma unroll
          for (int j = 0; j < 8; ++j) { vv[t * 128 + c0 + j] = bf2f((bf16_t)v0[j]); vv[t * 128 + c0 + 8 + j] = bf2f((bf16_t)v1[j]); }
          const f32x4* sp = (const f32x4*)(dS + (size_t)ci * 8192) + tid * 4;
#pragma unroll
          for (int j = 0; j < 4; ++j) *(LAS f32x4*)(Sp + tid * 16 + j * 4) = sp[j]; }
        __syncthreads();
        if (wid < 4) {
            if (wid < 3) { const int ti = wid == 0 ? 0 : 1, si = wid == 2 ? 1 : 0; f32x16 acc = {};
#pragma unroll 8
                for (int d0 = 0; d0 < 64; d0 += 2) { const float av = qe[(32 * ti + l32) * 65 + d0 + hi], bv = ke[(32 * si + l32) * 65 + d0 + hi];
                    acc = __builtin_amdgcn_mfma_f32_32x32x2f32(av, bv, acc, 0, 0, 0); }
#pragma unroll
                for (int r = 0; r < 16; ++r) { const int t = 32 * ti + crow32(r, hi), s = 32 * si + l32; At[t * 65 + s] = (s <= t) ? acc[r] : 0.f; } }
            else {
#pragma unroll
                for (int r = 0; r < 16; ++r) At[crow32(r, hi) * 65 + 32 + l32] = 0.f; }
        }
        __syncthreads();
        f32x16 acc = {}; const int ti = wid >> 2, ei = wid & 3;
#pragma unroll 8
        for (int s0 = 0; s0 < 64; s0 += 2) { const float av = At[(32 * ti + l32) * 65 + s0 + hi], bv = vv[(s0 + hi) * 128 + 32 * ei + l32];
            acc = __builtin_amdgcn_mfma_f32_32x32x2f32(av, bv, acc, 0, 0, 0); }
#pragma unroll 8
        for (int d0 = 0; d0 < 64; d0 += 2) { const float av = qe[(32 * ti + l32) * 65 + d0 + hi], bv = Sp[(d0 + hi) * 128 + 32 * ei + l32];
            acc = __builtin_amdgcn_mfma_f32_32x32x2f32(av, bv, acc, 0, 0, 0); }
        __syncthreads();
#pragma unroll
        for (int r = 0; r < 16; ++r) Sp[(32 * ti + crow32(r, hi)) * 128 + 32 * ei + l32] = acc[r];
        __syncthreads();
        { const int t = tid >> 3, e0 = (tid & 7) * 16; float ov[16]; float ss = 0.f;
#pragma unroll
          for (int j = 0; j < 4; ++j) { const f32x4 x = *(const LAS f32x4*)(Sp + t * 128 + e0 + 4 * j); ov[4 * j] = x[0]; ov[4 * j + 1] = x[1]; ov[4 * j + 2] = x[2]; ov[4 * j + 3] = x[3];
              ss += (x[0] * x[0] + x[1] * x[1]) + (x[2] * x[2] + x[3] * x[3]); }
          ss += __shfl_xor(ss, 1); ss += __shfl_xor(ss, 2); ss += __shfl_xor(ss, 4);
          const float rs = rsqrtf(ss * (1.f / 128.f) + EPS);
          const bf16_t* rp = u1 + (size_t)(row0 + t) * U1W + C_RB + h * 128 + e0; const bf16x8 r0 = *(const bf16x8*)rp, r1 = *(const bf16x8*)(rp + 8);
          unsigned w[8];
#pragma unroll
          for (int j = 0; j < 4; ++j) { w[j] = pk2(ov[2 * j] * rs * go[e0 + 2 * j] * bf2f((bf16_t)r0[2 * j]), ov[2 * j + 1] * rs * go[e0 + 2 * j + 1] * bf2f((bf16_t)r0[2 * j + 1]));
              w[4 + j] = pk2(ov[8 + 2 * j] * rs * go[e0 + 8 + 2 * j] * bf2f((bf16_t)r1[2 * j]), ov[8 + 2 * j + 1] * rs * go[e0 + 8 + 2 * j + 1] * bf2f((bf16_t)r1[2 * j + 1])); }
          u32x4* yo = (u32x4*)(yb + (size_t)(row0 + t) * 512 + h * 128 + e0);
          yo[0] = (u32x4){w[0], w[1], w[2], w[3]}; yo[1] = (u32x4){w[4], w[5], w[6], w[7]}; }
        __syncthreads();
    }
}
__device__ __forceinline__ void dswa_combine(const Ctx& a, int gw, int NGW, int lane) {
    const bf16_t* dout = (const bf16_t*)(a.ws + WS_R3 + R3_DO); const float* lse = (const float*)(a.ws + WS_R3 + R3_LSE); bf16_t* yc = (bf16_t*)(a.ws + WS_R3 + R3_YC);
    const int hp = lane >> 5, e = 4 * (lane & 31);
    for (int row = gw; row < MTOK; row += NGW) {
        const float l0 = lse[(size_t)row * 6 + hp], l1 = lse[(size_t)row * 6 + 2 + hp], l2 = lse[(size_t)row * 6 + 4 + hp];
        const float mx = fmaxf(l0, fmaxf(l1, l2)); float w0 = expf(l0 - mx), w1 = expf(l1 - mx), w2 = expf(l2 - mx); const float inv = 1.f / (w0 + w1 + w2); w0 *= inv; w1 *= inv; w2 *= inv;
        const u32x2 a0 = *(const u32x2*)(dout + (size_t)row * 768 + hp * 128 + e), a1 = *(const u32x2*)(dout + (size_t)row * 768 + (2 + hp) * 128 + e), a2 = *(const u32x2*)(dout + (size_t)row * 768 + (4 + hp) * 128 + e);
        float o[4];
        o[0] = w0 * __uint_as_float(a0.x << 16) + w1 * __uint_as_float(a1.x << 16) + w2 * __uint_as_float(a2.x << 16);
        o[1] = w0 * __uint_as_float(a0.x & 0xffff0000u) + w1 * __uint_as_float(a1.x & 0xffff0000u) + w2 * __uint_as_float(a2.x & 0xffff0000u);
        o[2] = w0 * __uint_as_float(a0.y << 16) + w1 * __uint_as_float(a1.y << 16) + w2 * __uint_as_float(a2.y << 16);
        o[3] = w0 * __uint_as_float(a0.y & 0xffff0000u) + w1 * __uint_as_float(a1.y & 0xffff0000u) + w2 * __uint_as_float(a2.y & 0xffff0000u);
        u32x2 w; w.x = pk2(o[0], o[1]); w.y = pk2(o[2], o[3]); *(u32x2*)(yc + (size_t)row * 256 + hp * 128 + e) = w;
    }
}

constexpr int N_MLA_UNITS = 12 * 64, N_DSWA_UNITS = 12 * 64, N_ATT_UNITS = N_MLA_UNITS + N_DSWA_UNITS;
__device__ __forceinline__ void phase_attention(const Ctx& a, int l, LAS unsigned char* lds, volatile LAS unsigned* qword, const int wv, const int qsel) {
    const int tid0 = wv * 64 + lane_id_v();
    unsigned* head = (unsigned*)(a.ws + WS_CTL) + CW_QUEUE + 64 * l + 1024 * qsel;
    const bf16_t* u1 = (const bf16_t*)(a.ws + WS_R2);
    for (;;) {
        if (tid0 == 0) *qword = __hip_atomic_fetch_add(head, 1u, __ATOMIC_RELAXED, __HIP_MEMORY_SCOPE_AGENT);
        __syncthreads();
        const int uid = (int)__builtin_amdgcn_readfirstlane(*qword);
        if (uid >= N_ATT_UNITS) break;
        att::AUnit u;
        if (uid < N_MLA_UNITS) {
            const int qb = 63 - uid / 12, bh = uid % 12, b = bh / 6, h = bh % 6;
            u.Q = (const bf16_t*)(a.ws + WS_QKV + QKV_Q) + ((size_t)bh * SEQ + 256 * qb) * 192; u.qpitch = 192;
            u.K = (const bf16_t*)(a.ws + WS_QKV + QKV_K) + (size_t)bh * SEQ * 192; u.kpitch = 192;
            u.V = (const bf16_t*)(a.ws + WS_QKV + QKV_V) + (size_t)bh * SEQ * 128; u.vpitch = 128;
            u.O = (bf16_t*)(a.ws + WS_R3 + R3_YA) + ((size_t)(b * SEQ + 256 * qb)) * 768 + h * 128; u.opitch = 768;
            u.lse = nullptr; u.lsepitch = 0; u.q0 = 256 * qb; u.j_lo = 0; u.j_hi = 4 * qb + 4; u.bias_c = 0.f;
            att::attn_unit<192, 0>(lds, u, wv);
        } else {
            const int v = uid - N_MLA_UNITS, b = v / 384, hh = (v / 64) % 6, idx = v % 64, g = hh >> 1, dil = g == 0 ? 1 : (g == 1 ? 4 : 16), nb = 64 / dil, r = idx / nb, qb = idx % nb;
            const size_t tok0 = (size_t)b * SEQ + r;
            u.Q = u1 + (tok0 + (size_t)256 * qb * dil) * U1W + C_QC + hh * 128; u.qpitch = (size_t)dil * U1W;
            u.K = u1 + tok0 * U1W + C_KC + hh * 128; u.kpitch = (size_t)dil * U1W;
            u.V = u1 + tok0 * U1W + C_VC + hh * 128; u.vpitch = (size_t)dil * U1W;
            u.O = (bf16_t*)(a.ws + WS_R3 + R3_DO) + (tok0 + (size_t)256 * qb * dil) * 768 + hh * 128; u.opitch = (size_t)dil * 768;
            u.lse = (float*)(a.ws + WS_R3 + R3_LSE) + (tok0 + (size_t)256 * qb * dil) * 6 + hh; u.lsepitch = (size_t)dil * 6;
            u.q0 = 256 * qb; u.j_lo = 4 * qb - 2 > 0 ? 4 * qb - 2 : 0; u.j_hi = 4 * qb + 4;
            u.bias_c = exp2f(-8.f * (float)(hh + 1) / 6.f) * (float)dil * LOG2E;
            att::attn_unit<128, 1>(lds, u, wv);
        }
    }
    __syncthreads();
}

constexpr int NPL = 12, NPH = 1 + NPL * DEPTH;
__global__ void __launch_bounds__(NTHR, 2) hybrid_fwd(Args args) {
    extern __shared__ __attribute__((aligned(16))) unsigned char lds_raw[];
    LAS unsigned char* lds = (LAS unsigned char*)lds_raw;
    const int tid = threadIdx.x;
    const int wv = __builtin_amdgcn_readfirstlane(tid >> 6);
    const int G = gridDim.x, bid = blockIdx.x, NGW = G * NWAVES;
#define LAUNDER() int tz_ = lane_id_v(); asm volatile("" : "+v"(tz_)); const int lane = tz_, wave = wv, gw = bid * NWAVES + wave
    volatile LAS unsigned* lctl = (volatile LAS unsigned*)(lds + LDSCTL_OFF);
    for (int u = tid; u < (LDS_BYTES - LDSCTL_OFF) / 4; u += NTHR) lctl[u] = 0u;
    __syncthreads();
    const int lo = args.ph_lo, hi = args.ph_hi;
    unsigned* ctl = (unsigned*)(args.ws + WS_CTL);
    XcdBarrier bar; bar.bar = ctl + CW_BAR; bar.x = 0; bar.st = lctl + 8; bar.wv = wv;
    if (hi - lo > 1) bar = xcd_barrier_post(ctl + CW_BAR, lctl + 8, wv);
#ifndef PH_MASK
#define PH_MASK 0xFFFF
#endif
#define IN(k) (lo <= (k) && (k) < hi)
#define EN(j) ((PH_MASK >> (j)) & 1)
#define DUMMY_OUT(p) (args.qsel ? (float*)(wz + WS_R3) : (p))
#define DUMMY_XB(p) (args.qsel ? (bf16_t*)(wz + WS_QKV) : (p))
#define DUMMY_XB2(p) (args.qsel ? (bf16_t*)(wz + WS_R2) : (p))
#define DUMMY_SSQ(p) (args.qsel ? (float*)(wz + WS_GLA) : (p))
#define SEAM(k) do { if (IN(k) && IN((k) + 1)) xcd_barrier<false>(bar); } while (0)
    unsigned char* ws = args.ws;
    volatile LAS unsigned long long* ptab = (volatile LAS unsigned long long*)(lds + LDSCTL_OFF + 256);
    if (tid < 27) ptab[tid] = (unsigned long long)args.in[tid];
    __syncthreads();
    Ctx cx; cx.ws = ws; cx.ptab = ptab;
    float* xres = args.out;
#define WSP() unsigned char* wz = ws; asm volatile("" : "+s"(wz)); \
    bf16_t* W = (bf16_t*)(wz + WS_W); bf16_t* xb = (bf16_t*)(wz + WS_XB); float* ssq = (float*)(wz + WS_SSQ); bf16_t* h1 = (bf16_t*)(wz + WS_R1); bf16_t* u2 = (bf16_t*)(wz + WS_R1); \
    bf16_t* u1 = (bf16_t*)(wz + WS_R2); float* m32 = (float*)(wz + WS_R2); bf16_t* mb = (bf16_t*)(wz + WS_QKV); bf16_t* qraw = (bf16_t*)(wz + WS_R3 + R3_QRAW); bf16_t* kvraw = (bf16_t*)(wz + WS_R3 + R3_KVRAW); \
    bf16_t* ya = (bf16_t*)(wz + WS_R3 + R3_YA); bf16_t* yb = (bf16_t*)(wz + WS_R3 + R3_YB); bf16_t* yc = (bf16_t*)(wz + WS_R3 + R3_YC); \
    (void)W; (void)xb; (void)ssq; (void)h1; (void)u2; (void)u1; (void)m32; (void)mb; (void)qraw; (void)kvraw; (void)ya; (void)yb; (void)yc

    if (EN(12) && IN(0)) { LAUNDER(); phase_prologue(cx, gw, NGW, lane); phase_wconv(cx, 0, lds, gw, NGW, wave, lane); }
    if (IN(0) && IN(1)) xcd_barrier<true>(bar);
    for (int l = 0; l < DEPTH; ++l) {
        const int pb = 1 + NPL * l;
        if (EN(0) && IN(pb + 0)) { LAUNDER(); if (l > 0) phase_wconv(cx, l, lds, gw, NGW, wave, lane); }
        SEAM(pb + 0);
        if (EN(1) && IN(pb + 1)) { WSP();
            pg8::Gemm g{xb, W + W_GU1, MTOK, NGU, DM, DM}; pg8::StaticOrder S; S.init(MTOK, NGU, G, bid);
            pg8::EpiSwiGLU E{ssq, h1, FF};
            pg8::gemm_phase<pg8::EpiSwiGLU, pg8::StaticOrder, true, true>(lds, g, S, E, wv);
        }
        SEAM(pb + 1);
        if (EN(2) && IN(pb + 2)) { WSP();
            pg8::Gemm g{h1, W + W_D1, MTOK, DM, FF, FF}; pg8::StaticOrder S; S.init(MTOK, DM, G, bid);
            pg8::EpiResid E{l == 0 ? cx.in(I_X) : (const float*)xres, DUMMY_OUT(xres), DUMMY_XB(xb), DUMMY_SSQ(ssq), 0.5f};
            pg8::gemm_phase<pg8::EpiResid, pg8::StaticOrder, true, true>(lds, g, S, E, wv);
        }
        SEAM(pb + 2);
        if (EN(3) && IN(pb + 3)) { WSP();
            pg8::Gemm g{xb, W + W_IN, MTOK, NIN, DM, DM}; pg8::StaticOrder S; S.init(MTOK, NIN, G, bid);
            pg8::EpiWin E{ssq, u1, u2, U1W, U2W};
            pg8::gemm_phase<pg8::EpiWin, pg8::StaticOrder, true, true>(lds, g, S, E, wv);
        }
        SEAM(pb + 3);
        if (EN(4) && IN(pb + 4)) { WSP();
            { pg8::Gemm g{u1 + C_CQ, W + W_UQ, MTOK, 1280, 512, U1W}; pg8::StaticOrder S; S.init(MTOK, 1280, G, bid);
              pg8::EpiBf16 E{qraw, QRAW_LD};
              pg8::gemm_phase<pg8::EpiBf16, pg8::StaticOrder, true, true>(lds, g, S, E, wv); }
            { pg8::Gemm g{u1 + C_CKV, W + W_UKV, MTOK, 1536, 256, U1W}; pg8::StaticOrder S; S.init(MTOK, 1536, G, bid);
              pg8::EpiBf16 E{kvraw, KVRAW_LD};
              pg8::gemm_phase<pg8::EpiBf16, pg8::StaticOrder, true, true>(lds, g, S, E, wv); }
        }
        SEAM(pb + 4);
        if (EN(5) && IN(pb + 5)) { LAUNDER(); phase_prep(cx, l, gw, NGW, lane, args.qsel == 0); gla_local(cx, l, lds, G, bid, wv); }
        SEAM(pb + 5);
        if (EN(6) && IN(pb + 6)) { if (bid < 128 && args.qsel == 0) gla_scan(cx, bid, wv); phase_attention(cx, l, lds, lctl + 16, wv, args.qsel); }
        SEAM(pb + 6);
        if (EN(7) && IN(pb + 7)) { LAUNDER(); gla_out(cx, l, lds, G, bid, wv); dswa_combine(cx, gw, NGW, lane); }
        SEAM(pb + 7);
        if (EN(8) && IN(pb + 8)) { WSP();
            { pg8::Gemm g{ya, W + W_A, MTOK, DM, 768, 768}; pg8::StaticOrder S; S.init(MTOK, DM, G, bid);
              pg8::EpiMerge<0> E{u2, U2W, m32, mb};
              pg8::gemm_phase<pg8::EpiMerge<0>, pg8::StaticOrder, true, true>(lds, g, S, E, wv); }
            { pg8::Gemm g{yb, W + W_B, MTOK, DM, 512, 512}; pg8::StaticOrder S; S.init(MTOK, DM, G, bid);
              pg8::EpiMerge<1> E{u2 + 2048, U2W, m32, mb};
              pg8::gemm_phase<pg8::EpiMerge<1>, pg8::StaticOrder, true, true>(lds, g, S, E, wv); }
            { pg8::Gemm g{yc, W + W_C, MTOK, DM, 256, 256}; pg8::StaticOrder S; S.init(MTOK, DM, G, bid);
              pg8::EpiMerge<2> E{u2 + 4096, U2W, m32, mb};
              pg8::gemm_phase<pg8::EpiMerge<2>, pg8::StaticOrder, true, true>(lds, g, S, E, wv); }
        }
        SEAM(pb + 8);
        if (EN(9) && IN(pb + 9)) { WSP();
            pg8::Gemm g{mb, W + W_OUT, MTOK, DM, DM, DM}; pg8::StaticOrder S; S.init(MTOK, DM, G, bid);
            pg8::EpiResid E{xres, DUMMY_OUT(xres), DUMMY_XB2(xb), DUMMY_SSQ(ssq), 1.0f};
            pg8::gemm_phase<pg8::EpiResid, pg8::StaticOrder, true, true>(lds, g, S, E, wv);
        }
        SEAM(pb + 9);
        if (EN(10) && IN(pb + 10)) { WSP();
            pg8::Gemm g{xb, W + W_GU2, MTOK, NGU, DM, DM}; pg8::StaticOrder S; S.init(MTOK, NGU, G, bid);
            pg8::EpiSwiGLU E{ssq, h1, FF};
            pg8::gemm_phase<pg8::EpiSwiGLU, pg8::StaticOrder, true, true>(lds, g, S, E, wv);
        }
        SEAM(pb + 10);
        if (EN(11) && IN(pb + 11)) { WSP();
            pg8::Gemm g{h1, W + W_D2, MTOK, DM, FF, FF}; pg8::StaticOrder S; S.init(MTOK, DM, G, bid);
            pg8::EpiResid E{xres, DUMMY_OUT(xres), DUMMY_XB(xb), DUMMY_SSQ(ssq), 0.5f};
            pg8::gemm_phase<pg8::EpiResid, pg8::StaticOrder, true, true>(lds, g, S, E, wv);
        }
        SEAM(pb + 11);
    }
#undef IN
#undef SEAM
}

extern "C" void kernel_launch(void* const* d_in, const int* in_sizes, int n_in, void* d_out, int out_size, void* d_ws, size_t ws_size, hipStream_t stream) {
    static int grid = 0;
    if (grid == 0) {
        if (n_in != 27 || out_size != MTOK * DM || ws_size < WS_END) { fprintf(stderr, "kernel_launch: unexpected problem: n_in %d out %d ws %zu (need %zu)\n", n_in, out_size, ws_size, (size_t)WS_END); grid = -1; return; }
        int dev = 0, cus = 0, per_cu = 0;
        if (hipGetDevice(&dev) != hipSuccess || hipDeviceGetAttribute(&cus, hipDeviceAttributeMultiprocessorCount, dev) != hipSuccess) { grid = -1; return; }
        if (hipFuncSetAttribute((const void*)hybrid_fwd, hipFuncAttributeMaxDynamicSharedMemorySize, LDS_BYTES) != hipSuccess) { fprintf(stderr, "kernel_launch: hipFuncSetAttribute failed\n"); grid = -1; return; }
        if (hipOccupancyMaxActiveBlocksPerMultiprocessor(&per_cu, (const void*)hybrid_fwd, NTHR, LDS_BYTES) != hipSuccess || per_cu < 1)
            fprintf(stderr, "kernel_launch: occupancy query reports %d workgroups per CU\n", per_cu);
        (void)hipGetLastError();
        grid = cus;
    }
    if (grid < 0) return;
    if (hipMemsetAsync((char*)d_ws + WS_CTL, 0, CTL_BYTES, stream) != hipSuccess) return;
    Args a{};
    for (int i = 0; i < 27; ++i) a.in[i] = (const float*)d_in[i];
    a.out = (float*)d_out; a.ws = (unsigned char*)d_ws;
#if MK_SINGLE
    a.ph_lo = 0; a.ph_hi = NPH;
    hipLaunchKernelGGL(hybrid_fwd, dim3(grid), dim3(NTHR), LDS_BYTES, stream, a);
#else
    for (int p = 0; p < NPH; ++p) { a.ph_lo = p; a.ph_hi = p + 1; a.qsel = 0; hipLaunchKernelGGL(hybrid_fwd, dim3(grid), dim3(NTHR), LDS_BYTES, stream, a);
#ifdef PROBE_DUP
        if (p >= 1 && ((PROBE_DUP >> ((p - 1) % NPL)) & 1)) { a.qsel = 1; hipLaunchKernelGGL(hybrid_fwd, dim3(grid), dim3(NTHR), LDS_BYTES, stream, a); }
#endif
    }
#endif
    const hipError_t le = hipPeekAtLastError();
    if (le != hipSuccess) fprintf(stderr, "kernel_launch: launch failed: %s\n", hipGetErrorName(le));
}
```

Before: 30.09 ms.

## Pipeline attention with async LDS DMA, ping-pong waves, per-XCD queues, bf16 merge buffer

The attention unit now loads K/V tiles with direct global-to-LDS loads into swizzled buffers, using triple-buffered V and double-buffered K. Waves are split into two groups that interleave softmax and PV with QK, and scheduling priority is raised around the MFMA sections. The PV tile reads are software-pipelined, and the attention work queue is split into per-XCD queues with a new MLA/DSWA unit mapping meant to improve L2 locality. Separately, the merge epilogue accumulates in a bf16 buffer instead of fp32, which cuts memory traffic but adds rounding between branches. The queue layout change relies on control-word sizes and on a zeroing step that is not shown.

```diff
diff --git a/kernel.hip b/kernel.hip
--- a/kernel.hip
+++ b/kernel.hip
@@ -281,30 +281,27 @@
 };
 template <int MODE> struct EpiMerge {
     static constexpr bool PERM = true, AFTER_DRAIN = false;
-    const bf16_t* gate; int ldg; float* m32; bf16_t* mb;
+    const bf16_t* gate; int ldg; bf16_t* mb;
     __device__ __forceinline__ void operator()(const f32x4 (&acc)[2][2][4][2], const Unit& u, int wr, int wc, int fr, int fq) const {
         const int row0 = u.pm * BM + wr * 64 + fr, col0 = u.pn * BM + wc * 32 + 8 * fq;
 #pragma unroll
-        for (int ai = 0; ai < 2; ++ai)
-#pragma unroll
-            for (int mp = 0; mp < 2; ++mp) {
-                u32x4 gw[2][2]; f32x4 mv[2][2][2];
-#pragma unroll
-                for (int mi = 0; mi < 2; ++mi)
-#pragma unroll
-                    for (int bj = 0; bj < 2; ++bj) { const int row = row0 + ai * HALF + (2 * mp + mi) * 16, col = col0 + bj * HALF; const size_t off = (size_t)row * 2048 + col;
-                        gw[mi][bj] = *(const u32x4*)(gate + (size_t)row * ldg + col);
-                        if (MODE >= 1) { mv[mi][bj][0] = *(const f32x4*)(m32 + off); mv[mi][bj][1] = *(const f32x4*)(m32 + off + 4); } }
-#pragma unroll
-                for (int mi = 0; mi < 2; ++mi)
-#pragma unroll
-                    for (int bj = 0; bj < 2; ++bj) { const int m = 2 * mp + mi; const int row = row0 + ai * HALF + m * 16, col = col0 + bj * HALF; const size_t off = (size_t)row * 2048 + col;
-                        f32x4 g0, g1; unpack8(gw[mi][bj], g0, g1);
-                        f32x4 v0 = g0 * acc[ai][bj][m][0], v1 = g1 * acc[ai][bj][m][1];
-                        if (MODE >= 1) { v0 += mv[mi][bj][0]; v1 += mv[mi][bj][1]; }
-                        if (MODE <= 1) { *(f32x4*)(m32 + off) = v0; *(f32x4*)(m32 + off + 4) = v1; }
-                        else *(u32x4*)(mb + off) = pack8(v0, v1); }
-                asm volatile("" ::: "memory"); }
+        for (int ai = 0; ai < 2; ++ai) {
+            u32x4 gw[4][2], mw[4][2];
+#pragma unroll
+            for (int m = 0; m < 4; ++m)
+#pragma unroll
+                for (int bj = 0; bj < 2; ++bj) { const int row = row0 + ai * HALF + m * 16, col = col0 + bj * HALF;
+                    gw[m][bj] = *(const u32x4*)(gate + (size_t)row * ldg + col);
+                    if (MODE >= 1) mw[m][bj] = *(const u32x4*)(mb + (size_t)row * 2048 + col); }
+#pragma unroll
+            for (int m = 0; m < 4; ++m)
+#pragma unroll
+                for (int bj = 0; bj < 2; ++bj) { const int row = row0 + ai * HALF + m * 16, col = col0 + bj * HALF;
+                    f32x4 g0, g1; unpack8(gw[m][bj], g0, g1);
+                    f32x4 v0 = g0 * acc[ai][bj][m][0], v1 = g1 * acc[ai][bj][m][1];
+                    if (MODE >= 1) { f32x4 p0, p1; unpack8(mw[m][bj], p0, p1); v0 += p0; v1 += p1; }
+                    *(u32x4*)(mb + (size_t)row * 2048 + col) = pack8(v0, v1); }
+            asm volatile("" ::: "memory"); }
     }
 };
 }
@@ -341,7 +338,7 @@
 namespace att {
 constexpr int SHM_V = 64 * 128 * 2;
 constexpr int K_OFF = 2 * SHM_V;
-template <int DQK> struct Geo { static constexpr int KP = DQK * 2 + 16, SHM_K = 64 * KP, NCH = DQK / 8, NKST = (64 * NCH) / 512, WS_OFF = K_OFF + 2 * SHM_K; };
+template <int DQK> struct Geo { static constexpr int KP = DQK * 2 + 16, SHM_K = 64 * KP, NCH = DQK / 8, NKST = (64 * NCH) / 512, WS_OFF = K_OFF + 2 * SHM_K, K_OFF3 = 3 * SHM_V, WS_OFF3 = K_OFF3 + 2 * SHM_K; };
 __device__ __forceinline__ int v_st(int k, int c) { const int kk = (k & ~0xC) | ((k & 4) << 1) | ((k & 8) >> 1); return ((kk >> 3) * 4 + (c >> 5)) * 512 + ((kk & 7) * 32 + (c & 31)) * 2; }
 __device__ __forceinline__ int v_rd_base(int lane) { return ((lane & 3) << 3) | (((lane >> 2) & 3) << 6) | (((lane >> 4) & 1) << 5) | (((lane >> 5) & 1) << 8); }
 constexpr int v_rd_off(int d0, int ks, int half) { return d0 * 512 + ks * 4096 + half * 2048; }
@@ -350,92 +347,106 @@
 
 __device__ __forceinline__ void pv_tile(f32x16* o, int vb, bf16x8 pa0, bf16x8 pa1, bf16x8 pa2, bf16x8 pa3) {
 #define TRRD(dst, off) asm volatile("ds_read_b64_tr_b16 %0, %1 offset:%2" : "=&v"(dst) : "v"(vb), "i"(off) : "memory")
-#define PV_D0(d0) do { s16x4 l0, l1, l2, l3, h0, h1, h2, h3; constexpr int b_ = v_rd_off(d0, 0, 0); \
-        TRRD(l0, b_); TRRD(h0, b_ + 2048); TRRD(l1, b_ + 4096); TRRD(h1, b_ + 6144); TRRD(l2, b_ + 8192); TRRD(h2, b_ + 10240); TRRD(l3, b_ + 12288); TRRD(h3, b_ + 14336); \
-        asm volatile("s_waitcnt lgkmcnt(0)" ::: "memory"); SBAR(); \
-        o[d0] = __builtin_amdgcn_mfma_f32_32x32x16_bf16(pa0, (bf16x8){l0[0], l0[1], l0[2], l0[3], h0[0], h0[1], h0[2], h0[3]}, o[d0], 0, 0, 0); \
-        o[d0] = __builtin_amdgcn_mfma_f32_32x32x16_bf16(pa1, (bf16x8){l1[0], l1[1], l1[2], l1[3], h1[0], h1[1], h1[2], h1[3]}, o[d0], 0, 0, 0); \
-        o[d0] = __builtin_amdgcn_mfma_f32_32x32x16_bf16(pa2, (bf16x8){l2[0], l2[1], l2[2], l2[3], h2[0], h2[1], h2[2], h2[3]}, o[d0], 0, 0, 0); \
-        o[d0] = __builtin_amdgcn_mfma_f32_32x32x16_bf16(pa3, (bf16x8){l3[0], l3[1], l3[2], l3[3], h3[0], h3[1], h3[2], h3[3]}, o[d0], 0, 0, 0); } while (0)
-    PV_D0(0); PV_D0(1); PV_D0(2); PV_D0(3);
-#undef PV_D0
+#define PV_RD(S, d0) do { constexpr int b_ = v_rd_off(d0, 0, 0); TRRD(S##l0, b_); TRRD(S##h0, b_ + 2048); TRRD(S##l1, b_ + 4096); TRRD(S##h1, b_ + 6144); \
+        TRRD(S##l2, b_ + 8192); TRRD(S##h2, b_ + 10240); TRRD(S##l3, b_ + 12288); TRRD(S##h3, b_ + 14336); } while (0)
+#define PV_MM(S, d0) do { \
+        o[d0] = __builtin_amdgcn_mfma_f32_32x32x16_bf16(pa0, (bf16x8){S##l0[0], S##l0[1], S##l0[2], S##l0[3], S##h0[0], S##h0[1], S##h0[2], S##h0[3]}, o[d0], 0, 0, 0); \
+        o[d0] = __builtin_amdgcn_mfma_f32_32x32x16_bf16(pa1, (bf16x8){S##l1[0], S##l1[1], S##l1[2], S##l1[3], S##h1[0], S##h1[1], S##h1[2], S##h1[3]}, o[d0], 0, 0, 0); \
+        o[d0] = __builtin_amdgcn_mfma_f32_32x32x16_bf16(pa2, (bf16x8){S##l2[0], S##l2[1], S##l2[2], S##l2[3], S##h2[0], S##h2[1], S##h2[2], S##h2[3]}, o[d0], 0, 0, 0); \
+        o[d0] = __builtin_amdgcn_mfma_f32_32x32x16_bf16(pa3, (bf16x8){S##l3[0], S##l3[1], S##l3[2], S##l3[3], S##h3[0], S##h3[1], S##h3[2], S##h3[3]}, o[d0], 0, 0, 0); } while (0)
+    s16x4 Al0, Al1, Al2, Al3, Ah0, Ah1, Ah2, Ah3, Bl0, Bl1, Bl2, Bl3, Bh0, Bh1, Bh2, Bh3;
+    PV_RD(A, 0); PV_RD(B, 1);
+    asm volatile("s_waitcnt lgkmcnt(8)" ::: "memory"); SBAR(); PV_MM(A, 0); SBAR(); PV_RD(A, 2);
+    asm volatile("s_waitcnt lgkmcnt(8)" ::: "memory"); SBAR(); PV_MM(B, 1); SBAR(); PV_RD(B, 3);
+    asm volatile("s_waitcnt lgkmcnt(8)" ::: "memory"); SBAR(); PV_MM(A, 2); SBAR();
+    asm volatile("s_waitcnt lgkmcnt(0)" ::: "memory"); SBAR(); PV_MM(B, 3);
+#undef PV_MM
+#undef PV_RD
 #undef TRRD
 }
 
 struct AUnit { const bf16_t* Q; const bf16_t* K; const bf16_t* V; bf16_t* O; float* lse; size_t qpitch, kpitch, vpitch, opitch, lsepitch; int q0, j_lo, j_hi; float bias_c; };
 
+template <int DQK> __device__ __forceinline__ int k_chunk_swz(int row, int c) {
+    if (DQK == 192) return (c & ~7) | ((c & 7) ^ ((row >> 1) & 7));
+    return c ^ (((row >> 1) & 7) | ((row & 1) << 3));
+}
 template <int DQK, int MODE>
 __device__ __forceinline__ void attn_unit(LAS unsigned char* lds, const AUnit& u, const int wv) {
     using G = Geo<DQK>;
+    constexpr int PK = DQK * 2, SHK = 64 * PK, NCH = DQK / 8, NKD = (64 * NCH) / 512;
+    constexpr int KOFF = 3 * SHM_V, WOFF = KOFF + 2 * SHK;
     int tid_ = wv * 64 + lane_id_v(); asm volatile("" : "+v"(tid_));
     const int tid = tid_, wid = __builtin_amdgcn_readfirstlane(tid >> 6), lane = tid & 63, r32 = lane & 31, hi = lane >> 5;
-    LAS unsigned char* V_lds = lds; LAS unsigned char* K_lds = lds + K_OFF;
-    LAS float* wsl = (LAS float*)(lds + G::WS_OFF) + wid * 64; LAS float* li_l = wsl; LAS float* al_l = wsl + 32;
+    LAS unsigned char* V_lds = lds; LAS unsigned char* K_lds = lds + KOFF;
+    LAS float* wsl = (LAS float*)(lds + WOFF) + wid * 64; LAS float* li_l = wsl; LAS float* al_l = wsl + 32;
     bf16x8 qr[DQK / 16];
     { const bf16_t* qrow = u.Q + (size_t)(wid * 32 + r32) * u.qpitch + hi * 8;
 #pragma unroll
       for (int d0 = 0; d0 < DQK / 16; ++d0) qr[d0] = *(const bf16x8*)(qrow + d0 * 16); }
     float m_reg = -1e30f, l_reg = 0.f; f32x16 o[4] = {};
-    bf16x8 stk[G::NKST], stv0, stv1;
-    const int sr = tid >> 4, sc = (tid & 15) * 8, vst0 = v_st(sr, sc), vst1 = v_st(32 + sr, sc);
     const int vb0 = (int)(size_t)V_lds + v_rd_base(lane);
     const int qlo = u.q0 + wid * 32, qj = qlo + r32;
-#define ST_LOAD(t) do { const int k0_ = (t) * 64; _Pragma("unroll") for (int i_ = 0; i_ < G::NKST; ++i_) { const int cid_ = tid + 512 * i_, row_ = cid_ / G::NCH, ch_ = cid_ % G::NCH; \
-            stk[i_] = *(const bf16x8*)(u.K + (size_t)(k0_ + row_) * u.kpitch + ch_ * 8); } \
-        stv0 = *(const bf16x8*)(u.V + (size_t)(k0_ + sr) * u.vpitch + sc); stv1 = *(const bf16x8*)(u.V + (size_t)(k0_ + 32 + sr) * u.vpitch + sc); } while (0)
-#define ST_WRITE(bf) do { _Pragma("unroll") for (int i_ = 0; i_ < G::NKST; ++i_) { const int cid_ = tid + 512 * i_, row_ = cid_ / G::NCH, ch_ = cid_ % G::NCH; \
-            *(LAS bf16x8*)(K_lds + (bf) * G::SHM_K + row_ * G::KP + ch_ * 16) = stk[i_]; } \
-        *(LAS bf16x8*)(V_lds + (bf) * SHM_V + vst0) = stv0; *(LAS bf16x8*)(V_lds + (bf) * SHM_V + vst1) = stv1; } while (0)
-    ST_LOAD(u.j_lo);
-    for (int t = u.j_lo; t < u.j_hi; ++t) {
-        const int buf = (t - u.j_lo) & 1;
-        VM_WAIT(); ST_WRITE(buf);
-        __syncthreads();
-        if (t + 1 < u.j_hi) ST_LOAD(t + 1);
-        f32x16 p0 = {}, p1 = {};
-        { const LAS unsigned char* kb = K_lds + buf * G::SHM_K + r32 * G::KP + hi * 16;
-#pragma unroll
-          for (int d0 = 0; d0 < DQK / 16; ++d0) { const bf16x8 b0 = *(const LAS bf16x8*)(kb + d0 * 32), b1 = *(const LAS bf16x8*)(kb + 32 * G::KP + d0 * 32);
-              p0 = __builtin_amdgcn_mfma_f32_32x32x16_bf16(b0, qr[d0], p0, 0, 0, 0);
-              p1 = __builtin_amdgcn_mfma_f32_32x32x16_bf16(b1, qr[d0], p1, 0, 0, 0); } }
-        const float NEG = -__builtin_inff(); const int kb0 = t * 64;
-        if (MODE == 0) {
-            if (kb0 + 63 > qlo) {
-#pragma unroll
-                for (int r = 0; r < 16; ++r) { const int key = kb0 + (r & 3) + 8 * (r >> 2) + 4 * hi; if (key > qj) p0[r] = NEG; if (key + 32 > qj) p1[r] = NEG; } }
-        } else {
-#pragma unroll
-            for (int r = 0; r < 16; ++r) { const int dist = qj - (kb0 + (r & 3) + 8 * (r >> 2) + 4 * hi), dist2 = dist - 32;
-                p0[r] = ((unsigned)dist <= 128u) ? p0[r] - u.bias_c * (float)dist : NEG;
-                p1[r] = ((unsigned)dist2 <= 128u) ? p1[r] - u.bias_c * (float)dist2 : NEG; }
-        }
-        float pmax = p0[0];
-#pragma unroll
-        for (int r = 1; r < 16; ++r) pmax = fmaxf(pmax, p0[r]);
-#pragma unroll
-        for (int r = 0; r < 16; ++r) pmax = fmaxf(pmax, p1[r]);
-        { auto rr = __builtin_amdgcn_permlane32_swap(__float_as_uint(pmax), __float_as_uint(pmax), false, false); pmax = fmaxf(__uint_as_float(rr[0]), __uint_as_float(rr[1])); }
-        const float mn = fmaxf(m_reg, pmax); const float alpha = __builtin_amdgcn_exp2f(m_reg - mn); m_reg = mn;
-#pragma unroll
-        for (int r = 0; r < 16; ++r) { p0[r] = __builtin_amdgcn_exp2f(p0[r] - mn); p1[r] = __builtin_amdgcn_exp2f(p1[r] - mn); }
-        float ps = 0.f;
-#pragma unroll
-        for (int r = 0; r < 16; ++r) ps += p0[r] + p1[r];
-        { auto rr = __builtin_amdgcn_permlane32_swap(__float_as_uint(ps), __float_as_uint(ps), false, false); ps = __uint_as_float(rr[0]) + __uint_as_float(rr[1]); }
-        l_reg = l_reg * alpha + ps;
-        bf16x8 pa0, pa1, pa2, pa3;
+    const bool lead = wid < 4;
+    const float NEG = -__builtin_inff();
+    size_t ksrc[NKD], vsrc[2];
+#pragma unroll
+    for (int i = 0; i < NKD; ++i) { const int sl = (i * 8 + wid) * 64 + lane, row = sl / NCH, cs = sl % NCH; ksrc[i] = (size_t)row * u.kpitch + (size_t)k_chunk_swz<DQK>(row, cs) * 8; }
+#pragma unroll
+    for (int i = 0; i < 2; ++i) { const int off = ((i * 8 + wid) * 64 + lane) * 16, sub = off >> 9, kk = ((sub >> 2) << 3) | ((off & 511) >> 6), c = ((sub & 3) << 5) | ((off & 63) >> 1);
+        const int k = (kk & ~0xC) | ((kk & 4) << 1) | ((kk & 8) >> 1); vsrc[i] = (size_t)k * u.vpitch + c; }
+#define ST_DMA(t, kbf, vbf) do { const bf16_t* kt_ = u.K + (size_t)(t) * 64 * u.kpitch; const bf16_t* vt_ = u.V + (size_t)(t) * 64 * u.vpitch; \
+        _Pragma("unroll") for (int i_ = 0; i_ < NKD; ++i_) __builtin_amdgcn_global_load_lds((const unsigned*)(kt_ + ksrc[i_]), (LAS unsigned*)(K_lds + (kbf) * SHK + (i_ * 8 + wid) * 1024), 16, 0, 0); \
+        _Pragma("unroll") for (int i_ = 0; i_ < 2; ++i_) __builtin_amdgcn_global_load_lds((const unsigned*)(vt_ + vsrc[i_]), (LAS unsigned*)(V_lds + (vbf) * SHM_V + (i_ * 8 + wid) * 1024), 16, 0, 0); } while (0)
+    int kra[4];
+#pragma unroll
+    for (int q = 0; q < 4; ++q) kra[q] = (int)(size_t)K_lds + r32 * PK + 16 * (((2 * q + hi) ^ ((r32 >> 1) & 7))) + (DQK == 128 ? ((r32 & 1) << 7) : 0);
+#define KFRAG(KB_, d0_, half_) (*(const LAS bf16x8*)(size_t)(unsigned)((DQK == 192 ? kra[(d0_) & 3] + (KB_) * SHK + 128 * ((d0_) >> 2) : ((kra[(d0_) & 3] + (KB_) * SHK) ^ (((d0_) >> 2) << 7))) + (half_) * 32 * PK))
+#define QK_TILE(T_, KB_) do { p0 = f32x16{}; p1 = f32x16{}; \
+        { __builtin_amdgcn_s_setprio(1); bf16x8 kfa[3], kfb[3]; \
+          kfa[0] = KFRAG(KB_, 0, 0); kfb[0] = KFRAG(KB_, 0, 1); kfa[1] = KFRAG(KB_, 1, 0); kfb[1] = KFRAG(KB_, 1, 1); \
+          _Pragma("unroll") for (int d0 = 0; d0 < DQK / 16; ++d0) { \
+              if (d0 + 2 < DQK / 16) { kfa[(d0 + 2) % 3] = KFRAG(KB_, d0 + 2, 0); kfb[(d0 + 2) % 3] = KFRAG(KB_, d0 + 2, 1); } \
+              p0 = __builtin_amdgcn_mfma_f32_32x32x16_bf16(kfa[d0 % 3], qr[d0], p0, 0, 0, 0); \
+              p1 = __builtin_amdgcn_mfma_f32_32x32x16_bf16(kfb[d0 % 3], qr[d0], p1, 0, 0, 0); SBAR(); } __builtin_amdgcn_s_setprio(0); } \
+        const int kb0 = (T_) * 64; \
+        if (MODE == 0) { if (kb0 + 63 > qlo) { _Pragma("unroll") for (int r = 0; r < 16; ++r) { const int key = kb0 + (r & 3) + 8 * (r >> 2) + 4 * hi; if (key > qj) p0[r] = NEG; if (key + 32 > qj) p1[r] = NEG; } } } \
+        else { _Pragma("unroll") for (int r = 0; r < 16; ++r) { const int dist = qj - (kb0 + (r & 3) + 8 * (r >> 2) + 4 * hi), dist2 = dist - 32; \
+                p0[r] = ((unsigned)dist <= 128u) ? p0[r] - u.bias_c * (float)dist : NEG; p1[r] = ((unsigned)dist2 <= 128u) ? p1[r] - u.bias_c * (float)dist2 : NEG; } } } while (0)
 #define PK4(P, B_, OUT) do { unsigned a0 = cvtpk(P[B_ + 0], P[B_ + 1]), a1 = cvtpk(P[B_ + 2], P[B_ + 3]); unsigned b0 = cvtpk(P[B_ + 4], P[B_ + 5]), b1 = cvtpk(P[B_ + 6], P[B_ + 7]); \
         auto r0 = __builtin_amdgcn_permlane32_swap(a0, b0, false, false); auto r1 = __builtin_amdgcn_permlane32_swap(a1, b1, false, false); \
         u32x4 w = {r0[0], r1[0], r0[1], r1[1]}; OUT = *reinterpret_cast<bf16x8*>(&w); } while (0)
-        PK4(p0, 0, pa0); PK4(p0, 8, pa1); PK4(p1, 0, pa2); PK4(p1, 8, pa3);
-#undef PK4
-        if (__any(alpha < 1.f)) { if (hi == 0) al_l[r32] = alpha; LDS_WAIT();
-#pragma unroll
-            for (int r = 0; r < 16; ++r) { const float a = al_l[(r & 3) + 8 * (r >> 2) + 4 * hi];
-#pragma unroll
-                for (int d = 0; d < 4; ++d) o[d][r] *= a; } }
-        pv_tile(o, vb0 + buf * SHM_V, pa0, pa1, pa2, pa3);
-    }
+#define SOFTMAX_TILE() do { float pmax = p0[0]; \
+        _Pragma("unroll") for (int r = 1; r < 16; ++r) pmax = fmaxf(pmax, p0[r]); \
+        _Pragma("unroll") for (int r = 0; r < 16; ++r) pmax = fmaxf(pmax, p1[r]); \
+        { auto rr = __builtin_amdgcn_permlane32_swap(__float_as_uint(pmax), __float_as_uint(pmax), false, false); pmax = fmaxf(__uint_as_float(rr[0]), __uint_as_float(rr[1])); } \
+        const float mn = fmaxf(m_reg, pmax); const float alpha = __builtin_amdgcn_exp2f(m_reg - mn); m_reg = mn; \
+        _Pragma("unroll") for (int r = 0; r < 16; ++r) { p0[r] = __builtin_amdgcn_exp2f(p0[r] - mn); p1[r] = __builtin_amdgcn_exp2f(p1[r] - mn); } \
+        float ps = 0.f; \
+        _Pragma("unroll") for (int r = 0; r < 16; ++r) ps += p0[r] + p1[r]; \
+        { auto rr = __builtin_amdgcn_permlane32_swap(__float_as_uint(ps), __float_as_uint(ps), false, false); ps = __uint_as_float(rr[0]) + __uint_as_float(rr[1]); } \
+        l_reg = l_reg * alpha + ps; \
+        PK4(p0, 0, pa0); PK4(p0, 8, pa1); PK4(p1, 0, pa2); PK4(p1, 8, pa3); \
+        if (__any(alpha < 1.f)) { if (hi == 0) al_l[r32] = alpha; LDS_WAIT(); \
+            _Pragma("unroll") for (int r = 0; r < 16; ++r) { const float a_ = al_l[(r & 3) + 8 * (r >> 2) + 4 * hi]; \
+                _Pragma("unroll") for (int d = 0; d < 4; ++d) o[d][r] *= a_; } } } while (0)
+#define PV_TILE(VB_) do { __builtin_amdgcn_s_setprio(1); pv_tile(o, vb0 + (VB_) * SHM_V, pa0, pa1, pa2, pa3); __builtin_amdgcn_s_setprio(0); } while (0)
+    f32x16 p0, p1; bf16x8 pa0, pa1, pa2, pa3;
+    int kbuf = 0, vbuf = 0, vprev = 0;
+    ST_DMA(u.j_lo, 0, 0);
+#define TILE_TOP() VM_WAIT(); __syncthreads(); if (t + 1 < u.j_hi) ST_DMA(t + 1, kbuf ^ 1, (vbuf == 2 ? 0 : vbuf + 1))
+#define TILE_NEXT() vprev = vbuf; kbuf ^= 1; vbuf = vbuf == 2 ? 0 : vbuf + 1
+    if (lead) {
+        { const int t = u.j_lo; TILE_TOP(); QK_TILE(t, kbuf); SOFTMAX_TILE(); TILE_NEXT(); }
+        for (int t = u.j_lo + 1; t < u.j_hi; ++t) { TILE_TOP(); PV_TILE(vprev); QK_TILE(t, kbuf); SOFTMAX_TILE(); TILE_NEXT(); }
+        PV_TILE(vprev);
+    } else {
+        { const int t = u.j_lo; TILE_TOP(); QK_TILE(t, kbuf); TILE_NEXT(); }
+        for (int t = u.j_lo + 1; t < u.j_hi; ++t) { TILE_TOP(); { const int vp_ = vprev; SOFTMAX_TILE(); PV_TILE(vp_); } QK_TILE(t, kbuf); TILE_NEXT(); }
+        SOFTMAX_TILE(); PV_TILE(vprev);
+    }
+#undef TILE_TOP
+#undef TILE_NEXT
     if (hi == 0) li_l[r32] = l_reg; LDS_WAIT();
     float rli[16];
 #pragma unroll
@@ -448,8 +459,12 @@
             if ((r32 & 1) == 0) *(unsigned*)(Ow + (size_t)orow * u.opitch + d0 * 32 + r32) = cvtpk(v, vn); } }
     if (MODE == 1) { if (hi == 0) u.lse[(size_t)(wid * 32 + r32) * u.lsepitch] = (m_reg + __log2f(l_reg)) * LN2; }
     __syncthreads();
-#undef ST_LOAD
-#undef ST_WRITE
+#undef ST_DMA
+#undef KFRAG
+#undef QK_TILE
+#undef PK4
+#undef SOFTMAX_TILE
+#undef PV_TILE
 }
 }
 
@@ -839,36 +854,42 @@
     }
 }
 
-constexpr int N_MLA_UNITS = 12 * 64, N_DSWA_UNITS = 12 * 64, N_ATT_UNITS = N_MLA_UNITS + N_DSWA_UNITS;
+constexpr int N_Q_MLA = 96, N_Q_UNITS = 192;
 __device__ __forceinline__ void phase_attention(const Ctx& a, int l, LAS unsigned char* lds, volatile LAS unsigned* qword, const int wv, const int qsel) {
     const int tid0 = wv * 64 + lane_id_v();
-    unsigned* head = (unsigned*)(a.ws + WS_CTL) + CW_QUEUE + 64 * l + 1024 * qsel;
     const bf16_t* u1 = (const bf16_t*)(a.ws + WS_R2);
-    for (;;) {
-        if (tid0 == 0) *qword = __hip_atomic_fetch_add(head, 1u, __ATOMIC_RELAXED, __HIP_MEMORY_SCOPE_AGENT);
-        __syncthreads();
-        const int uid = (int)__builtin_amdgcn_readfirstlane(*qword);
-        if (uid >= N_ATT_UNITS) break;
-        att::AUnit u;
-        if (uid < N_MLA_UNITS) {
-            const int qb = 63 - uid / 12, bh = uid % 12, b = bh / 6, h = bh % 6;
-            u.Q = (const bf16_t*)(a.ws + WS_QKV + QKV_Q) + ((size_t)bh * SEQ + 256 * qb) * 192; u.qpitch = 192;
-            u.K = (const bf16_t*)(a.ws + WS_QKV + QKV_K) + (size_t)bh * SEQ * 192; u.kpitch = 192;
-            u.V = (const bf16_t*)(a.ws + WS_QKV + QKV_V) + (size_t)bh * SEQ * 128; u.vpitch = 128;
-            u.O = (bf16_t*)(a.ws + WS_R3 + R3_YA) + ((size_t)(b * SEQ + 256 * qb)) * 768 + h * 128; u.opitch = 768;
-            u.lse = nullptr; u.lsepitch = 0; u.q0 = 256 * qb; u.j_lo = 0; u.j_hi = 4 * qb + 4; u.bias_c = 0.f;
-            att::attn_unit<192, 0>(lds, u, wv);
-        } else {
-            const int v = uid - N_MLA_UNITS, b = v / 384, hh = (v / 64) % 6, idx = v % 64, g = hh >> 1, dil = g == 0 ? 1 : (g == 1 ? 4 : 16), nb = 64 / dil, r = idx / nb, qb = idx % nb;
-            const size_t tok0 = (size_t)b * SEQ + r;
-            u.Q = u1 + (tok0 + (size_t)256 * qb * dil) * U1W + C_QC + hh * 128; u.qpitch = (size_t)dil * U1W;
-            u.K = u1 + tok0 * U1W + C_KC + hh * 128; u.kpitch = (size_t)dil * U1W;
-            u.V = u1 + tok0 * U1W + C_VC + hh * 128; u.vpitch = (size_t)dil * U1W;
-            u.O = (bf16_t*)(a.ws + WS_R3 + R3_DO) + (tok0 + (size_t)256 * qb * dil) * 768 + hh * 128; u.opitch = (size_t)dil * 768;
-            u.lse = (float*)(a.ws + WS_R3 + R3_LSE) + (tok0 + (size_t)256 * qb * dil) * 6 + hh; u.lsepitch = (size_t)dil * 6;
-            u.q0 = 256 * qb; u.j_lo = 4 * qb - 2 > 0 ? 4 * qb - 2 : 0; u.j_hi = 4 * qb + 4;
-            u.bias_c = exp2f(-8.f * (float)(hh + 1) / 6.f) * (float)dil * LOG2E;
-            att::attn_unit<128, 1>(lds, u, wv);
+    const int xcc = (int)(xb_xcc_id() & 7u);
+    for (int qi = 0; qi < 8; ++qi) {
+        const int x = (xcc + qi) & 7, j = x >> 1, odd = x & 1;
+        unsigned* head = (unsigned*)(a.ws + WS_CTL) + CW_QUEUE + 64 * (8 * l + x) + 4096 * qsel;
+        for (;;) {
+            if (tid0 == 0) *qword = __hip_atomic_fetch_add(head, 1u, __ATOMIC_RELAXED, __HIP_MEMORY_SCOPE_AGENT);
+            __syncthreads();
+            const int p = (int)__builtin_amdgcn_readfirstlane(*qword);
+            __syncthreads();
+            if (p >= N_Q_UNITS) break;
+            att::AUnit u;
+            if (p < N_Q_MLA) {
+                const int k = p / 3, r = p % 3;
+                const int bh = r == 1 ? 3 * j + 1 : 3 * j + 2 * odd, qb = r == 0 ? 63 - 2 * k : (r == 1 ? 62 - 2 * k + odd : 62 - 2 * k), b = bh / 6, h = bh % 6;
+                u.Q = (const bf16_t*)(a.ws + WS_QKV + QKV_Q) + ((size_t)bh * SEQ + 256 * qb) * 192; u.qpitch = 192;
+                u.K = (const bf16_t*)(a.ws + WS_QKV + QKV_K) + (size_t)bh * SEQ * 192; u.kpitch = 192;
+                u.V = (const bf16_t*)(a.ws + WS_QKV + QKV_V) + (size_t)bh * SEQ * 128; u.vpitch = 128;
+                u.O = (bf16_t*)(a.ws + WS_R3 + R3_YA) + ((size_t)(b * SEQ + 256 * qb)) * 768 + h * 128; u.opitch = 768;
+                u.lse = nullptr; u.lsepitch = 0; u.q0 = 256 * qb; u.j_lo = 0; u.j_hi = 4 * qb + 4; u.bias_c = 0.f;
+                att::attn_unit<192, 0>(lds, u, wv);
+            } else {
+                const int v = x * 96 + (p - N_Q_MLA), b = v / 384, hh = (v / 64) % 6, idx = v % 64, g = hh >> 1, dil = g == 0 ? 1 : (g == 1 ? 4 : 16), nb = 64 / dil, r = idx / nb, qb = idx % nb;
+                const size_t tok0 = (size_t)b * SEQ + r;
+                u.Q = u1 + (tok0 + (size_t)256 * qb * dil) * U1W + C_QC + hh * 128; u.qpitch = (size_t)dil * U1W;
+                u.K = u1 + tok0 * U1W + C_KC + hh * 128; u.kpitch = (size_t)dil * U1W;
+                u.V = u1 + tok0 * U1W + C_VC + hh * 128; u.vpitch = (size_t)dil * U1W;
+                u.O = (bf16_t*)(a.ws + WS_R3 + R3_DO) + (tok0 + (size_t)256 * qb * dil) * 768 + hh * 128; u.opitch = (size_t)dil * 768;
+                u.lse = (float*)(a.ws + WS_R3 + R3_LSE) + (tok0 + (size_t)256 * qb * dil) * 6 + hh; u.lsepitch = (size_t)dil * 6;
+                u.q0 = 256 * qb; u.j_lo = 4 * qb - 2 > 0 ? 4 * qb - 2 : 0; u.j_hi = 4 * qb + 4;
+                u.bias_c = exp2f(-8.f * (float)(hh + 1) / 6.f) * (float)dil * LOG2E;
+                att::attn_unit<128, 1>(lds, u, wv);
+            }
         }
     }
     __syncthreads();
@@ -952,13 +973,13 @@
         SEAM(pb + 7);
         if (EN(8) && IN(pb + 8)) { WSP();
             { pg8::Gemm g{ya, W + W_A, MTOK, DM, 768, 768}; pg8::StaticOrder S; S.init(MTOK, DM, G, bid);
-              pg8::EpiMerge<0> E{u2, U2W, m32, mb};
+              pg8::EpiMerge<0> E{u2, U2W, mb};
               pg8::gemm_phase<pg8::EpiMerge<0>, pg8::StaticOrder, true, true>(lds, g, S, E, wv); }
             { pg8::Gemm g{yb, W + W_B, MTOK, DM, 512, 512}; pg8::StaticOrder S; S.init(MTOK, DM, G, bid);
-              pg8::EpiMerge<1> E{u2 + 2048, U2W, m32, mb};
+              pg8::EpiMerge<1> E{u2 + 2048, U2W, mb};
               pg8::gemm_phase<pg8::EpiMerge<1>, pg8::StaticOrder, true, true>(lds, g, S, E, wv); }
             { pg8::Gemm g{yc, W + W_C, MTOK, DM, 256, 256}; pg8::StaticOrder S; S.init(MTOK, DM, G, bid);
-              pg8::EpiMerge<2> E{u2 + 4096, U2W, m32, mb};
+              pg8::EpiMerge<2> E{u2 + 4096, U2W, mb};
               pg8::gemm_phase<pg8::EpiMerge<2>, pg8::StaticOrder, true, true>(lds, g, S, E, wv); }
         }
         SEAM(pb + 8);
```

Measured after the change: 29.67 ms. Within noise of the previous version (-1.4%).
